# Kernel tuning notes

Hardware: AMD Instinct MI355X
Metric: run time of the kernel (lower is better)

Reference implementation:

```python
"""One inference step of a 1-layer hybrid streaming encoder (parallel head groups, Hymba-style).

Each layer has two sub-layers, each with a pre-RMSNorm and adaLN shift/scale/gate from the
per-sequence conditioning vector c.
  1. Token mixing. One combined input projection. Its columns are split between
     - group A: multi-head latent attention (DeepSeek-V3 style). Low-rank q and kv latents,
       a decoupled shared rotary key, per-head QK RMS-norm, block-causal chunk mask.
     - group B: gated linear attention (GLA). Low-rank sigmoid forget gate with tau=16,
       per-token causal recurrence evaluated in 64-frame blocks, per-head RMS-norm and swish
       output gate.
     The two groups' outputs are concatenated and passed through one output projection.
  2. Channel mixing. A gated ConvFFN: up-projection, then a causal depthwise width-3
     convolution over positions on the activation branch, then GELU times the linear gate
     branch, then the down-projection.

Inputs
  x_prompt (BATCH,SEQ,D_MODEL), x_sample (DEC_BATCH,DEC_SEQ,D_MODEL)
  c_prompt (BATCH,D_MODEL), c_sample (DEC_BATCH,D_MODEL)
  cache_ckv (DEPTH,DEC_BATCH,PAST_LEN,MLA_KV_RANK): normalised kv latents of the past frames
  cache_kpe (DEPTH,DEC_BATCH,PAST_LEN,MLA_ROPE): raw (un-rotated) shared rotary keys
  state_gla (DEPTH,DEC_BATCH,GLA_HEADS,GLA_DK,GLA_DV): GLA recurrent state
  state_ffn_conv (DEPTH,DEC_BATCH,CONV_W-1,FFN_DIM): last up-projected rows of the ConvFFN
  followed by the per-layer weights (leading DEPTH axis).

Returns the tuple
  (y_prompt (BATCH,SEQ,D_MODEL), y_sample (DEC_BATCH,DEC_SEQ,D_MODEL),
   ckv_prompt (DEPTH,BATCH,SEQ,MLA_KV_RANK), kpe_prompt (DEPTH,BATCH,SEQ,MLA_ROPE),
   gla_prompt (DEPTH,BATCH,GLA_HEADS,GLA_DK,GLA_DV), conv_prompt (DEPTH,BATCH,CONV_W-1,FFN_DIM),
   ckv_sample (DEPTH,DEC_BATCH,DEC_SEQ,MLA_KV_RANK), kpe_sample (DEPTH,DEC_BATCH,DEC_SEQ,MLA_ROPE),
   gla_sample (DEPTH,DEC_BATCH,GLA_HEADS,GLA_DK,GLA_DV), conv_sample (DEPTH,DEC_BATCH,CONV_W-1,FFN_DIM))
"""
import jax, jax.numpy as jnp
from jax import lax

D_MODEL = 1024
BATCH = 8
SEQ = 8192
DEPTH = 1
DEC_BATCH = 8
DEC_SEQ = 64
PAST_LEN = 1024

CHUNK = 64
Q_BLOCK = 128
MLA_HEADS = 8
MLA_NOPE = 64
MLA_ROPE = 32
MLA_QK = MLA_NOPE + MLA_ROPE
MLA_V = 64
MLA_Q_RANK = 384
MLA_KV_RANK = 256
ROPE_THETA = 10000.0
GLA_HEADS = 4
GLA_DK = 64
GLA_DV = 128
GLA_GATE_RANK = 16
GLA_TAU = 16.0
MIX_WIDTH = MLA_HEADS * MLA_V + GLA_HEADS * GLA_DV
FFN_DIM = 2816
CONV_W = 3
EPS = 1e-6
COL_SIZES = (MLA_Q_RANK, MLA_KV_RANK, MLA_ROPE, GLA_HEADS * GLA_DK, GLA_HEADS * GLA_DK,
             GLA_HEADS * GLA_DV, GLA_GATE_RANK, GLA_HEADS * GLA_DV)
IN_COLS = (MLA_Q_RANK + MLA_KV_RANK + MLA_ROPE + 2 * GLA_HEADS * GLA_DK
           + GLA_HEADS * GLA_DV + GLA_GATE_RANK + GLA_HEADS * GLA_DV)


def _rms(x, g):
    xf = x.astype(jnp.float32)
    y = xf * lax.rsqrt(jnp.mean(xf * xf, axis=-1, keepdims=True) + EPS)
    return (y * g.astype(jnp.float32)).astype(x.dtype)


def _rope(x, pos):
    half = MLA_ROPE // 2
    inv = 1.0 / (ROPE_THETA ** (jnp.arange(half, dtype=jnp.float32) / half))
    ang = pos.astype(jnp.float32)[:, None] * inv[None, :]
    cos = jnp.cos(ang)[None, :, None, :]
    sin = jnp.sin(ang)[None, :, None, :]
    xr = x[..., MLA_NOPE:].astype(jnp.float32)
    x1, x2 = xr[..., :half], xr[..., half:]
    rot = jnp.concatenate([x1 * cos - x2 * sin, x2 * cos + x1 * sin], axis=-1).astype(x.dtype)
    return jnp.concatenate([x[..., :MLA_NOPE], rot], axis=-1)


def _split_cols(p):
    out, o = [], 0
    for n in COL_SIZES:
        out.append(p[..., o:o + n])
        o += n
    return out


def _adaln(c, w_ada, b_ada):
    return jnp.split(jax.nn.silu(c) @ w_ada + b_ada, 6, axis=-1)


def _modulate(x, g, shift, scale):
    return _rms(x, g) * (1.0 + scale[:, None, :]) + shift[:, None, :]


def _mla_queries(q_lat, pos, g_qa, w_uq, g_qn):
    B, L, _ = q_lat.shape
    q = (_rms(q_lat, g_qa) @ w_uq).reshape(B, L, MLA_HEADS, MLA_QK)
    return _rope(_rms(q, g_qn), pos)


def _mla_keys(ckv, kpe, pos, w_ukv, g_kn):
    B, L, _ = ckv.shape
    kv = (ckv @ w_ukv).reshape(B, L, MLA_HEADS, MLA_NOPE + MLA_V)
    k_nope, v = kv[..., :MLA_NOPE], kv[..., MLA_NOPE:]
    k_pe = jnp.broadcast_to(kpe[:, :, None, :], (B, L, MLA_HEADS, MLA_ROPE)).astype(k_nope.dtype)
    k = jnp.concatenate([k_nope, k_pe], axis=-1)
    return _rope(_rms(k, g_kn), pos), v


def _attend(q, k, v, q_pos, k_pos):
    s = jnp.einsum('bqhd,bkhd->bhqk', q, k, preferred_element_type=jnp.float32) * (MLA_QK ** -0.5)
    visible = (k_pos[None, :] // CHUNK) <= (q_pos[:, None] // CHUNK)
    s = jnp.where(visible[None, None], s, jnp.finfo(jnp.float32).min)
    p = jax.nn.softmax(s, axis=-1).astype(v.dtype)
    return jnp.einsum('bhqk,bkhd->bqhd', p, v)


def _gla_log_forget(g_lr, w_a2, b_a2):
    z = (g_lr @ w_a2 + b_a2).astype(jnp.float32)
    return jax.nn.log_sigmoid(z) / GLA_TAU


def _gla_chunk(q, k, v, lg, s0):
    q, k, v = (t.astype(jnp.float32) for t in (q, k, v))
    L = q.shape[2]
    b = jnp.cumsum(lg, axis=2)
    causal = jnp.tril(jnp.ones((L, L), dtype=bool))
    diff = b[:, :, :, None, :] - b[:, :, None, :, :]
    decay = jnp.exp(jnp.where(causal[None, None, :, :, None], diff, -jnp.inf))
    a = jnp.einsum('bhid,bhjd,bhijd->bhij', q, k, decay)
    o = (jnp.einsum('bhij,bhje->bhie', a, v)
         + jnp.einsum('bhid,bhde->bhie', q * jnp.exp(b), s0))
    b_last = b[:, :, -1, :]
    s = (jnp.exp(b_last)[..., None] * s0
         + jnp.einsum('bhjd,bhje->bhde', k * jnp.exp(b_last[:, :, None, :] - b), v))
    return o, s


def _conv_ffn(h, hist, p):
    L = h.shape[1]
    a, g = jnp.split(h @ p['w_up'], 2, axis=-1)
    a_ext = jnp.concatenate([hist.astype(a.dtype), a], axis=1)
    conv = p['b_conv']
    for j in range(CONV_W):
        conv = conv + p['w_conv'][j] * a_ext[:, j:j + L]
    y = (jax.nn.gelu(conv) * g) @ p['w_down']
    return y, a_ext[:, L:]


def _mixer_inputs(x, c, p):
    B, L, _ = x.shape
    mods = _adaln(c, p['w_ada'], p['b_ada'])
    h = _modulate(x, p['g_norm1'], mods[0], mods[1])
    q_lat, kv_lat, kpe, gq, gk, gv, g_lr, og = _split_cols(h @ p['w_in'])
    ckv = _rms(kv_lat, p['g_kva'])
    gla = (gq.reshape(B, L, GLA_HEADS, GLA_DK) * (GLA_DK ** -0.5),
           gk.reshape(B, L, GLA_HEADS, GLA_DK),
           gv.reshape(B, L, GLA_HEADS, GLA_DV),
           _gla_log_forget(g_lr, p['w_a2'], p['b_a2']).reshape(B, L, GLA_HEADS, GLA_DK))
    return mods, q_lat, ckv, kpe, gla, og


def _layer_out(x, o_mla, o_gla, og, mods, conv_hist, p):
    B, L, _ = x.shape
    o_gla = _rms(o_gla.astype(x.dtype), p['g_gla']) * jax.nn.silu(og.reshape(B, L, GLA_HEADS, GLA_DV))
    mixed = jnp.concatenate([o_mla.reshape(B, L, MLA_HEADS * MLA_V),
                             o_gla.reshape(B, L, GLA_HEADS * GLA_DV)], axis=-1) @ p['w_out']
    x = x + mods[2][:, None, :] * mixed
    h = _modulate(x, p['g_norm2'], mods[3], mods[4])
    f, new_hist = _conv_ffn(h, conv_hist, p)
    return x + mods[5][:, None, :] * f, new_hist


def _layer_prompt(x, c, p):
    B, L, _ = x.shape
    pos = jnp.arange(L, dtype=jnp.int32)
    mods, q_lat, ckv, kpe, (gq, gk, gv, lg), og = _mixer_inputs(x, c, p)
    q = _mla_queries(q_lat, pos, p['g_qa'], p['w_uq'], p['g_qn'])
    k, v = _mla_keys(ckv, kpe, pos, p['w_ukv'], p['g_kn'])
    nb = L // Q_BLOCK
    q_blocks = q.reshape(B, nb, Q_BLOCK, MLA_HEADS, MLA_QK).swapaxes(0, 1)
    pos_blocks = pos.reshape(nb, Q_BLOCK)
    o_mla = lax.map(lambda blk: _attend(blk[0], k, v, blk[1], pos), (q_blocks, pos_blocks))
    o_mla = o_mla.swapaxes(0, 1).reshape(B, L, MLA_HEADS, MLA_V)
    nc = L // CHUNK
    to_blocks = lambda t: t.reshape(B, nc, CHUNK, GLA_HEADS, t.shape[-1]).transpose(1, 0, 3, 2, 4)
    s0 = jnp.zeros((B, GLA_HEADS, GLA_DK, GLA_DV), jnp.float32)

    def step(s, blk):
        o_b, s_new = _gla_chunk(blk[0], blk[1], blk[2], blk[3], s)
        return s_new, o_b

    s_fin, o_gla = lax.scan(step, s0, (to_blocks(gq), to_blocks(gk), to_blocks(gv), to_blocks(lg)))
    o_gla = o_gla.transpose(1, 0, 3, 2, 4).reshape(B, L, GLA_HEADS, GLA_DV)
    hist0 = jnp.zeros((B, CONV_W - 1, FFN_DIM), x.dtype)
    y, new_hist = _layer_out(x, o_mla, o_gla, og, mods, hist0, p)
    return y, ckv, kpe, s_fin, new_hist


def _layer_sample(x, c, cache_ckv, cache_kpe, s_gla, conv_hist, p):
    B, T, _ = x.shape
    P = cache_ckv.shape[1]
    q_pos = P + jnp.arange(T, dtype=jnp.int32)
    k_pos = jnp.arange(P + T, dtype=jnp.int32)
    mods, q_lat, ckv, kpe, (gq, gk, gv, lg), og = _mixer_inputs(x, c, p)
    q = _mla_queries(q_lat, q_pos, p['g_qa'], p['w_uq'], p['g_qn'])
    ckv_all = jnp.concatenate([cache_ckv.astype(ckv.dtype), ckv], axis=1)
    kpe_all = jnp.concatenate([cache_kpe.astype(kpe.dtype), kpe], axis=1)
    k, v = _mla_keys(ckv_all, kpe_all, k_pos, p['w_ukv'], p['g_kn'])
    o_mla = _attend(q, k, v, q_pos, k_pos)
    hd = lambda t: t.transpose(0, 2, 1, 3)
    o_gla, s_new = _gla_chunk(hd(gq), hd(gk), hd(gv), hd(lg), s_gla.astype(jnp.float32))
    o_gla = o_gla.transpose(0, 2, 1, 3)
    y, new_hist = _layer_out(x, o_mla, o_gla, og, mods, conv_hist, p)
    return y, ckv, kpe, s_new, new_hist


def setup_inputs(seed: int = 0) -> dict:
    key = jax.random.key(seed)
    ks = list(jax.random.split(key, 32))

    def nrm(i, shape, s=1.0):
        return jax.random.normal(ks[i], shape, jnp.float32) * s

    def gain(i, n):
        return 1.0 + nrm(i, (DEPTH, n), 0.02)

    return {
        'x_prompt': nrm(0, (BATCH, SEQ, D_MODEL)),
        'x_sample': nrm(1, (DEC_BATCH, DEC_SEQ, D_MODEL)),
        'c_prompt': nrm(2, (BATCH, D_MODEL)),
        'c_sample': nrm(3, (DEC_BATCH, D_MODEL)),
        'cache_ckv': nrm(4, (DEPTH, DEC_BATCH, PAST_LEN, MLA_KV_RANK)),
        'cache_kpe': nrm(5, (DEPTH, DEC_BATCH, PAST_LEN, MLA_ROPE)),
        'state_gla': nrm(6, (DEPTH, DEC_BATCH, GLA_HEADS, GLA_DK, GLA_DV)),
        'state_ffn_conv': nrm(7, (DEPTH, DEC_BATCH, CONV_W - 1, FFN_DIM)),
        'w_ada': nrm(8, (DEPTH, D_MODEL, 6 * D_MODEL), 0.5 * D_MODEL ** -0.5),
        'b_ada': nrm(9, (DEPTH, 6 * D_MODEL), 0.02),
        'g_norm1': gain(10, D_MODEL),
        'w_in': nrm(11, (DEPTH, D_MODEL, IN_COLS), D_MODEL ** -0.5),
        'g_qa': gain(12, MLA_Q_RANK),
        'w_uq': nrm(13, (DEPTH, MLA_Q_RANK, MLA_HEADS * MLA_QK), MLA_Q_RANK ** -0.5),
        'g_qn': gain(14, MLA_QK),
        'g_kva': gain(15, MLA_KV_RANK),
        'w_ukv': nrm(16, (DEPTH, MLA_KV_RANK, MLA_HEADS * (MLA_NOPE + MLA_V)), MLA_KV_RANK ** -0.5),
        'g_kn': gain(17, MLA_QK),
        'w_a2': nrm(18, (DEPTH, GLA_GATE_RANK, GLA_HEADS * GLA_DK), GLA_GATE_RANK ** -0.5),
        'b_a2': nrm(19, (DEPTH, GLA_HEADS * GLA_DK), 0.1),
        'g_gla': gain(20, GLA_DV),
        'w_out': nrm(21, (DEPTH, MIX_WIDTH, D_MODEL), MIX_WIDTH ** -0.5),
        'g_norm2': gain(22, D_MODEL),
        'w_up': nrm(23, (DEPTH, D_MODEL, 2 * FFN_DIM), D_MODEL ** -0.5),
        'w_conv': nrm(24, (DEPTH, CONV_W, FFN_DIM), CONV_W ** -0.5),
        'b_conv': nrm(25, (DEPTH, FFN_DIM), 0.02),
        'w_down': nrm(26, (DEPTH, FFN_DIM, D_MODEL), FFN_DIM ** -0.5),
    }


def reference(x_prompt, x_sample, c_prompt, c_sample, cache_ckv, cache_kpe, state_gla, state_ffn_conv,
              w_ada, b_ada, g_norm1, w_in, g_qa, w_uq, g_qn, g_kva, w_ukv, g_kn, w_a2, b_a2, g_gla,
              w_out, g_norm2, w_up, w_conv, b_conv, w_down):
    yp, ys = x_prompt, x_sample
    ckv_p, kpe_p, gla_p, conv_p = [], [], [], []
    ckv_s, kpe_s, gla_s, conv_s = [], [], [], []
    for l in range(DEPTH):
        p = {'w_ada': w_ada[l], 'b_ada': b_ada[l], 'g_norm1': g_norm1[l], 'w_in': w_in[l],
             'g_qa': g_qa[l], 'w_uq': w_uq[l], 'g_qn': g_qn[l], 'g_kva': g_kva[l],
             'w_ukv': w_ukv[l], 'g_kn': g_kn[l], 'w_a2': w_a2[l], 'b_a2': b_a2[l],
             'g_gla': g_gla[l], 'w_out': w_out[l], 'g_norm2': g_norm2[l], 'w_up': w_up[l],
             'w_conv': w_conv[l], 'b_conv': b_conv[l], 'w_down': w_down[l]}
        yp, a, b, s, h = _layer_prompt(yp, c_prompt, p)
        ckv_p.append(a); kpe_p.append(b); gla_p.append(s); conv_p.append(h)
        ys, a, b, s, h = _layer_sample(ys, c_sample, cache_ckv[l], cache_kpe[l], state_gla[l],
                                       state_ffn_conv[l], p)
        ckv_s.append(a); kpe_s.append(b); gla_s.append(s); conv_s.append(h)
    return (yp, ys, jnp.stack(ckv_p), jnp.stack(kpe_p), jnp.stack(gla_p), jnp.stack(conv_p),
            jnp.stack(ckv_s), jnp.stack(kpe_s), jnp.stack(gla_s), jnp.stack(conv_s))
```

## Files before the change

kernel.hip:

```cpp
#include <hip/hip_runtime.h>
#include <hip/hip_cooperative_groups.h>
#include <cstdio>
namespace cg = cooperative_groups;

typedef unsigned short u16;
typedef unsigned int u32;
using bf16x8 = __attribute__((ext_vector_type(8))) short;
using f32x4 = __attribute__((ext_vector_type(4))) float;
using f32x16 = __attribute__((ext_vector_type(16))) float;
typedef __bf16 bf2_t __attribute__((ext_vector_type(2)));
typedef float fl2_t __attribute__((ext_vector_type(2)));
#define DI __device__ __forceinline__

constexpr int NTOK = 66048;
constexpr int NPTOK = 65536;
constexpr int G3ROWS = 74240;
constexpr int PROJ_LD = 2224;
constexpr int C_KV = 384, C_KPE = 640, C_GQ = 672, C_GK = 928, C_GV = 1184, C_LR = 1696, C_OG = 1712;
constexpr float EPS = 1e-6f;

constexpr size_t O_Y = 0;
constexpr size_t O_CKVP = 67108864 + 524288;
constexpr size_t O_KPEP = O_CKVP + 16777216;
constexpr size_t O_GLAP = O_KPEP + 2097152;
constexpr size_t O_CONVP = O_GLAP + 262144;
constexpr size_t O_CKVS = O_CONVP + 45056;
constexpr size_t O_KPES = O_CKVS + 131072;
constexpr size_t O_GLAS = O_KPES + 16384;
constexpr size_t O_CONVS = O_GLAS + 262144;

constexpr size_t al256(size_t x) { return (x + 255) & ~size_t(255); }
constexpr size_t W_MODS = 0;
constexpr size_t W_ROPE = W_MODS + al256(16 * 6144 * 4);
constexpr size_t W_WIN = W_ROPE + al256(8192 * 16 * 8);
constexpr size_t W_WUQ = W_WIN + al256((size_t)2304 * 1024 * 2);
constexpr size_t W_WUKV = W_WUQ + al256((size_t)1024 * 384 * 2);
constexpr size_t W_WOUT = W_WUKV + al256((size_t)1024 * 256 * 2);
constexpr size_t W_WUP = W_WOUT + al256((size_t)1024 * 1024 * 2);
constexpr size_t W_WDN = W_WUP + al256((size_t)5632 * 1024 * 2);
constexpr size_t W_KPE = W_WDN + al256((size_t)1024 * 2816 * 2);
constexpr size_t W_DBUF = W_KPE + al256((size_t)G3ROWS * 32 * 4);
constexpr size_t W_H = W_DBUF + al256((size_t)4096 * 64 * 4);
constexpr size_t W_RA = W_H + al256((size_t)NTOK * 1024 * 2);
constexpr size_t W_PROJ = W_RA;
constexpr size_t W_QN = W_PROJ + al256((size_t)NTOK * PROJ_LD * 2);
constexpr size_t W_CKVB = W_QN + al256((size_t)NTOK * 384 * 2);
constexpr size_t W_RA_END = W_CKVB + al256((size_t)G3ROWS * 256 * 2);
constexpr size_t W_ACT = W_RA;
constexpr size_t W_RB = W_RA_END;
constexpr size_t W_QF = W_RB;
constexpr size_t W_KF = W_QF + al256((size_t)NTOK * 768 * 2);
constexpr size_t W_VTP = W_KF + al256((size_t)8 * G3ROWS * 96 * 2);
constexpr size_t W_VTS = W_VTP + al256((size_t)64 * 64 * 8192 * 2);
constexpr size_t W_RB_END = W_VTS + al256((size_t)64 * 64 * 1088 * 2);
constexpr size_t W_X1 = W_RB;
constexpr size_t W_U = W_RB_END;
constexpr size_t W_FIRST = W_U;
constexpr size_t W_LAST = W_FIRST + al256((size_t)1032 * 2 * 2816 * 2 * 4);
constexpr size_t W_END = W_U + (size_t)4096 * 8192 * 4;
static_assert(W_ACT + (size_t)NTOK * 2816 * 2 <= W_RA_END, "act alias");
static_assert(W_X1 + (size_t)NTOK * 1024 * 4 <= W_RB_END, "x1 alias");
static_assert(W_LAST + (size_t)1032 * 2 * 2816 * 4 <= W_END, "first/last alias");
static_assert(W_END <= (size_t)1073741824, "workspace");

struct P {
  const float *x_prompt, *x_sample, *c_prompt, *c_sample, *cache_ckv, *cache_kpe, *state_gla, *state_conv;
  const float *w_ada, *b_ada, *g_norm1, *w_in, *g_qa, *w_uq, *g_qn, *g_kva, *w_ukv, *g_kn, *w_a2, *b_a2, *g_gla,
      *w_out, *g_norm2, *w_up, *w_conv, *b_conv, *w_down;
  float* out;
  char* ws;
};

DI u32 pack2(float a, float b) { fl2_t v = {a, b}; bf2_t r = __builtin_convertvector(v, bf2_t); return __builtin_bit_cast(u32, r); }
DI float bflo(u32 u) { return __uint_as_float(u << 16); }
DI float bfhi(u32 u) { return __uint_as_float(u & 0xffff0000u); }
DI float wave_sum(float v) {
#pragma unroll
  for (int o = 32; o > 0; o >>= 1) v += __shfl_xor(v, o);
  return v;
}
DI int tok_seq(int r) { return r < NPTOK ? (r >> 13) : 8 + ((r - NPTOK) >> 6); }
DI int tok_pos(int r) { return r < NPTOK ? (r & 8191) : 1024 + ((r - NPTOK) & 63); }
DI int tok_g3row(int r) { return r < NPTOK ? r : NPTOK + ((r - NPTOK) >> 6) * 1088 + 1024 + ((r - NPTOK) & 63); }
DI const float* x_row(const P& p, int r) { return r < NPTOK ? p.x_prompt + (size_t)r * 1024 : p.x_sample + (size_t)(r - NPTOK) * 1024; }
DI float silu_f(float x) { return x / (1.f + __expf(-x)); }
DI float gelu_tanh(float x) {
  float x2 = x * x;
  float w = x * (-2.302208198f - 0.1029432397f * x2);
  return x * __builtin_amdgcn_rcpf(1.f + __builtin_amdgcn_exp2f(w));
}
DI void unpack8(uint4 v, float* d) {
  d[0] = bflo(v.x); d[1] = bfhi(v.x); d[2] = bflo(v.y); d[3] = bfhi(v.y);
  d[4] = bflo(v.z); d[5] = bfhi(v.z); d[6] = bflo(v.w); d[7] = bfhi(v.w);
}

DI void ph0_mods(const P& p, int unit, float* sm) {
  const int t = threadIdx.x;
  for (int i = t; i < 16 * 1024; i += 512) {
    int s = i >> 10, k = i & 1023;
    float c = (s < 8) ? p.c_prompt[s * 1024 + k] : p.c_sample[(s - 8) * 1024 + k];
    sm[k * 16 + s] = c / (1.f + expf(-c));
  }
  __syncthreads();
  const int col = unit * 64 + (t & 63), kq = t >> 6;
  float acc[16];
#pragma unroll
  for (int s = 0; s < 16; ++s) acc[s] = 0.f;
  for (int k = kq * 128; k < kq * 128 + 128; ++k) {
    float w = p.w_ada[(size_t)k * 6144 + col];
    const float4* sp = (const float4*)(sm + k * 16);
    float4 a0 = sp[0], a1 = sp[1], a2 = sp[2], a3 = sp[3];
    acc[0] += a0.x * w; acc[1] += a0.y * w; acc[2] += a0.z * w; acc[3] += a0.w * w;
    acc[4] += a1.x * w; acc[5] += a1.y * w; acc[6] += a1.z * w; acc[7] += a1.w * w;
    acc[8] += a2.x * w; acc[9] += a2.y * w; acc[10] += a2.z * w; acc[11] += a2.w * w;
    acc[12] += a3.x * w; acc[13] += a3.y * w; acc[14] += a3.z * w; acc[15] += a3.w * w;
  }
  __syncthreads();
#pragma unroll
  for (int s = 0; s < 16; ++s) sm[(kq * 16 + s) * 64 + (t & 63)] = acc[s];
  __syncthreads();
  float* mods = (float*)(p.ws + W_MODS);
  for (int i = t; i < 16 * 64; i += 512) {
    int s = i >> 6, c = i & 63;
    float v = p.b_ada[unit * 64 + c];
#pragma unroll
    for (int q = 0; q < 8; ++q) v += sm[(q * 16 + s) * 64 + c];
    mods[s * 6144 + unit * 64 + c] = v;
  }
  __syncthreads();
}

DI void ph0_transpose(const float* __restrict__ W, int K, int N, u16* __restrict__ Wt, int mode, int kt, int nt, float* sm) {
  const int t = threadIdx.x;
  const int n0 = nt * 64, k0 = kt * 64;
  int src0, nvalid = 64;
  if (mode == 0) { src0 = n0; nvalid = N - n0; }
  else if (mode == 1) { int h = n0 >> 7, c = n0 & 127; src0 = h * 96 + c; nvalid = 96 - c; }
  else { int j = n0 >> 7, c = n0 & 127; src0 = (c < 64) ? j * 64 : 2816 + j * 64; }
  const int col = t & 63;
#pragma unroll
  for (int i = 0; i < 8; ++i) {
    int k = (t >> 6) + 8 * i;
    float v = (col < nvalid) ? W[(size_t)(k0 + k) * N + src0 + col] : 0.f;
    sm[k * 65 + col] = v;
  }
  __syncthreads();
  {
    int id = t, n = id >> 3, kc = id & 7;
    const float* s = sm + (kc * 8) * 65 + n;
    uint4 o;
    o.x = pack2(s[0], s[65]); o.y = pack2(s[130], s[195]); o.z = pack2(s[260], s[325]); o.w = pack2(s[390], s[455]);
    *(uint4*)(Wt + (size_t)(n0 + n) * K + k0 + kc * 8) = o;
  }
  __syncthreads();
}

DI void phase0(const P& p, char* smem) {
  float* sm = (float*)smem;
  const int t = threadIdx.x;
  constexpr int U_MODS = 96, U_WIN = 576, U_WUQ = 96, U_WUKV = 64, U_WOUT = 256, U_WUP = 1408, U_WDN = 704, U_CKV = 128, U_KPE = 16, U_ROPE = 8;
  constexpr int TOTAL = U_MODS + U_WIN + U_WUQ + U_WUKV + U_WOUT + U_WUP + U_WDN + U_CKV + U_KPE + U_ROPE;
  for (int u0 = blockIdx.x; u0 < TOTAL; u0 += gridDim.x) {
    int u = u0;
    if (u < U_MODS) { ph0_mods(p, u, sm); continue; }
    u -= U_MODS;
    if (u < U_WIN) { ph0_transpose(p.w_in, 1024, 2224, (u16*)(p.ws + W_WIN), 0, u / 36, u % 36, sm); continue; }
    u -= U_WIN;
    if (u < U_WUQ) { ph0_transpose(p.w_uq, 384, 768, (u16*)(p.ws + W_WUQ), 1, u / 16, u % 16, sm); continue; }
    u -= U_WUQ;
    if (u < U_WUKV) { ph0_transpose(p.w_ukv, 256, 1024, (u16*)(p.ws + W_WUKV), 0, u / 16, u % 16, sm); continue; }
    u -= U_WUKV;
    if (u < U_WOUT) { ph0_transpose(p.w_out, 1024, 1024, (u16*)(p.ws + W_WOUT), 0, u / 16, u % 16, sm); continue; }
    u -= U_WOUT;
    if (u < U_WUP) { ph0_transpose(p.w_up, 1024, 5632, (u16*)(p.ws + W_WUP), 2, u / 88, u % 88, sm); continue; }
    u -= U_WUP;
    if (u < U_WDN) { ph0_transpose(p.w_down, 2816, 1024, (u16*)(p.ws + W_WDN), 0, u / 16, u % 16, sm); continue; }
    u -= U_WDN;
    if (u < U_CKV) {
      u16* ckvb = (u16*)(p.ws + W_CKVB);
#pragma unroll
      for (int i = 0; i < 4; ++i) {
        int id = t + 512 * i;
        int row = u * 64 + (id >> 5), c8 = id & 31;
        int sb = row >> 10, pp = row & 1023;
        const float4* src = (const float4*)(p.cache_ckv + (size_t)row * 256 + c8 * 8);
        float4 a = src[0], b = src[1];
        uint4 o = {pack2(a.x, a.y), pack2(a.z, a.w), pack2(b.x, b.y), pack2(b.z, b.w)};
        *(uint4*)(ckvb + (size_t)(NPTOK + sb * 1088 + pp) * 256 + c8 * 8) = o;
      }
      continue;
    }
    u -= U_CKV;
    if (u < U_KPE) {
      float* kpa = (float*)(p.ws + W_KPE);
#pragma unroll
      for (int i = 0; i < 8; ++i) {
        int id = t + 512 * i;
        int row = u * 512 + (id >> 3), c4 = id & 7;
        int sb = row >> 10, pp = row & 1023;
        float4 v = *(const float4*)(p.cache_kpe + (size_t)row * 32 + c4 * 4);
        *(float4*)(kpa + (size_t)(NPTOK + sb * 1088 + pp) * 32 + c4 * 4) = v;
      }
      continue;
    }
    u -= U_KPE;
    {
      float2* rope = (float2*)(p.ws + W_ROPE);
      for (int i = 0; i < 32; ++i) {
        int e = u * 16384 + i * 512 + t;
        int pos = e >> 4, idx = e & 15;
        int q = idx >> 2, r = idx & 3;
        float base = (r == 0) ? 1.f : (r == 1) ? 0.5623413251903491f : (r == 2) ? 0.31622776601683794f : 0.1778279410038923f;
        float sc = (q == 0) ? 1.f : (q == 1) ? 0.1f : (q == 2) ? 0.01f : 0.001f;
        float inv = base * sc;
        float ang = (float)pos * inv;
        double rev = (double)ang * 0.15915494309189535;
        rev -= floor(rev);
        float fr = (float)rev;
        rope[e] = make_float2(__builtin_amdgcn_cosf(fr), __builtin_amdgcn_sinf(fr));
      }
    }
  }
}

DI void prenorm_phase(const P& p, bool from_x1, const float* __restrict__ g, int shift_idx, int scale_idx) {
  const int lane = threadIdx.x & 63, wave = threadIdx.x >> 6;
  const float* mods = (const float*)(p.ws + W_MODS);
  u16* hb = (u16*)(p.ws + W_H);
  const float* x1 = (const float*)(p.ws + W_X1);
  for (int r = blockIdx.x * 8 + wave; r < NTOK; r += gridDim.x * 8) {
    const float* xr = from_x1 ? x1 + (size_t)r * 1024 : x_row(p, r);
    const int s = tok_seq(r);
    float4 v[4];
    float ss = 0.f;
#pragma unroll
    for (int i = 0; i < 4; ++i) {
      v[i] = ((const float4*)xr)[lane + 64 * i];
      ss += v[i].x * v[i].x + v[i].y * v[i].y + v[i].z * v[i].z + v[i].w * v[i].w;
    }
    ss = wave_sum(ss);
    const float rstd = rsqrtf(ss * (1.f / 1024.f) + EPS);
#pragma unroll
    for (int i = 0; i < 4; ++i) {
      int col = (lane + 64 * i) * 4;
      float4 gg = *(const float4*)(g + col);
      float4 sc = *(const float4*)(mods + s * 6144 + scale_idx * 1024 + col);
      float4 sh = *(const float4*)(mods + s * 6144 + shift_idx * 1024 + col);
      float a = v[i].x * rstd * gg.x * (1.f + sc.x) + sh.x;
      float b = v[i].y * rstd * gg.y * (1.f + sc.y) + sh.y;
      float c = v[i].z * rstd * gg.z * (1.f + sc.z) + sh.z;
      float d = v[i].w * rstd * gg.w * (1.f + sc.w) + sh.w;
      uint2 o = {pack2(a, b), pack2(c, d)};
      *(uint2*)(hb + (size_t)r * 1024 + col) = o;
    }
  }
}

constexpr int LDSK = 72;
constexpr int CTS = 132;

template <int MODE = 0, class Epi>
DI void gemm_phase(const u16* __restrict__ A, int lda, const u16* __restrict__ Bt, int K, int mtiles, int ntiles, const Epi& epi,
                   char* smem, int rot) {
  constexpr int GLK = 64;
  u16* As = (u16*)smem;
  u16* Bs = As + 2 * 256 * GLK;
  const int t = threadIdx.x, lane = t & 63, wave = t >> 6, wr = wave >> 2, wc = wave & 3;
  const int fr = lane & 15, fq = lane >> 4;
  const int nk = K >> 6;
  const int total = mtiles * ntiles;
  const int G = gridDim.x;
  const int srow = t >> 3, skc = (t & 7) * 8;
  const int swc = ((t & 7) ^ ((srow >> 1) & 7)) * 8;
  const int fsw = (fr >> 1) & 7;
  const int ro0 = ((fq ^ fsw) * 8), ro1 = (((fq ^ fsw) ^ 4) * 8);
  const int bb = ((int)blockIdx.x - (rot % G) + G) % G;
  const bool swz = ((G & 7) == 0);
  const int chunk = G >> 3;
  for (int r = 0; r * G < total; ++r) {
    const int item = swz ? ((r * 8 + (bb & 7)) * chunk + (bb >> 3)) : (r * G + bb);
    if (item >= total) continue;
    const int band = item / (8 * ntiles), rem = item - band * 8 * ntiles;
    const int bhgt = min(8, mtiles - band * 8);
    const int nt = rem / bhgt, mt = band * 8 + (rem - nt * bhgt);
    const u16* Ag = A + (size_t)(mt * 256) * lda;
    const u16* Bg = Bt + (size_t)(nt * 256) * K;
    const int voa = srow * lda + swc, vob = srow * K + swc;
    f32x4 acc[8][4];
#pragma unroll
    for (int i = 0; i < 8; ++i)
#pragma unroll
      for (int j = 0; j < 4; ++j) acc[i][j] = f32x4{0.f, 0.f, 0.f, 0.f};
    char* const la = (char*)As + t * 16;
    char* const lb = (char*)Bs + t * 16;
#define GLDS16(gp, lp) __builtin_amdgcn_global_load_lds((const unsigned*)(gp), (unsigned*)(lp), 16, 0, 0)
#pragma unroll
    for (int i = 0; i < 4; ++i) {
      GLDS16(Ag + (size_t)(64 * i) * lda + voa, la + i * 8192);
      GLDS16(Bg + (size_t)(64 * i) * K + vob, lb + i * 8192);
    }
    __syncthreads();
    for (int kt = 0; kt < nk; ++kt) {
      const bool more = (MODE == 2) ? false : (kt + 1 < nk);
      if (more) {
        const u16* ag = Ag + (kt + 1) * 64;
        const u16* bg = Bg + (kt + 1) * 64;
        const int bo = ((kt + 1) & 1) * 32768;
#pragma unroll
        for (int i = 0; i < 4; ++i) {
          GLDS16(ag + (size_t)(64 * i) * lda + voa, la + bo + i * 8192);
          GLDS16(bg + (size_t)(64 * i) * K + vob, lb + bo + i * 8192);
        }
      }
      __builtin_amdgcn_sched_barrier(0);
      const u16* as = As + (kt & 1) * 256 * GLK + (wr * 128 + fr) * GLK;
      const u16* bs = Bs + (kt & 1) * 256 * GLK + (wc * 64 + fr) * GLK;
      bf16x8 bc[4], bn[4], ac[2], an[2];
#pragma unroll
      for (int j = 0; j < 4; ++j) bc[j] = *(const bf16x8*)(bs + j * 16 * GLK + ro0);
#pragma unroll
      for (int i = 0; i < 2; ++i) ac[i] = *(const bf16x8*)(as + i * 16 * GLK + ro0);
#pragma unroll
      for (int g = 0; g < 8; ++g) {
        const int ih = g & 3;
        if (g < 7) {
          const int gn = g + 1;
#pragma unroll
          for (int i = 0; i < 2; ++i) an[i] = *(const bf16x8*)(as + ((gn & 3) * 2 + i) * 16 * GLK + ((gn >> 2) ? ro1 : ro0));
        }
        if (g == 3) {
#pragma unroll
          for (int j = 0; j < 4; ++j) bn[j] = *(const bf16x8*)(bs + j * 16 * GLK + ro1);
        }
#pragma unroll
        for (int i = 0; i < 2; ++i)
#pragma unroll
          for (int j = 0; j < 4; ++j) acc[ih * 2 + i][j] = __builtin_amdgcn_mfma_f32_16x16x32_bf16(bc[j], ac[i], acc[ih * 2 + i][j], 0, 0, 0);
        __builtin_amdgcn_sched_barrier(0);
        ac[0] = an[0]; ac[1] = an[1];
        if (g == 3) {
#pragma unroll
          for (int j = 0; j < 4; ++j) bc[j] = bn[j];
        }
      }
      __syncthreads();
    }
    if (MODE != 0) {
      float sum = 0.f;
#pragma unroll
      for (int i = 0; i < 8; ++i)
#pragma unroll
        for (int j = 0; j < 4; ++j) sum += acc[i][j][0] + acc[i][j][1] + acc[i][j][2] + acc[i][j][3];
      if (sum == 123456.789f) ((float*)smem)[t] = sum;
      continue;
    }
#pragma unroll
    for (int bj = 0; bj < 2; ++bj) {
      if ((wc >> 1) == bj) {
        float* cw = (float*)smem + wr * (128 * CTS) + fr * CTS + (wc & 1) * 64 + fq * 4;
#pragma unroll
        for (int i = 0; i < 8; ++i)
#pragma unroll
          for (int j = 0; j < 4; ++j) *(f32x4*)(cw + i * 16 * CTS + j * 16) = acc[i][j];
      }
      __syncthreads();
      {
        int te = t;
        asm volatile("" : "+v"(te));
        const float* Ce = (const float*)smem + (te >> 8) * (128 * CTS);
        epi(mt * 2 + (te >> 8), nt * 2 + bj, Ce, te & 255);
      }
      __syncthreads();
    }
  }
}

struct EpiProj {
  u16* proj;
  DI void operator()(int mt, int nt, const float* Ct, const int t) const {
#pragma unroll 2
    for (int i = 0; i < 8; ++i) {
      int id = t + 256 * i, row = id >> 4, c8 = id & 15;
      int col = nt * 128 + c8 * 8;
      if (col < PROJ_LD) {
        const float* c = Ct + row * CTS + c8 * 8;
        float4 a = *(const float4*)c, b = *(const float4*)(c + 4);
        uint4 o = {pack2(a.x, a.y), pack2(a.z, a.w), pack2(b.x, b.y), pack2(b.z, b.w)};
        *(uint4*)(proj + (size_t)(mt * 128 + row) * PROJ_LD + col) = o;
      }
    }
  }
};

struct EpiQ {
  u16* Qf; const float* g_qn; const float2* rope;
  DI void operator()(int mt, int nt, const float* Ct, const int t) const {
    const int row = t >> 1, half = t & 1;
    const int r = mt * 128 + row;
    const float QS = 0.14724445f;
    const float* c = Ct + row * CTS + half * 48;
    float ss = 0.f;
#pragma unroll 4
    for (int i = 0; i < 12; ++i) {
      float4 x = *(const float4*)(c + 4 * i);
      ss += x.x * x.x + x.y * x.y + x.z * x.z + x.w * x.w;
    }
    ss += __shfl_xor(ss, 1);
    const float rs = rsqrtf(ss * (1.f / 96.f) + EPS) * QS;
    u16* dst = Qf + ((size_t)r * 8 + nt) * 96 + half * 48;
    const float* g = g_qn + half * 48;
    const int nplain = half ? 2 : 6;
#pragma unroll 1
    for (int i = 0; i < nplain; ++i) {
      float4 x0 = *(const float4*)(c + 8 * i), x1 = *(const float4*)(c + 8 * i + 4);
      float4 g0 = *(const float4*)(g + 8 * i), g1 = *(const float4*)(g + 8 * i + 4);
      uint4 o = {pack2(x0.x * rs * g0.x, x0.y * rs * g0.y), pack2(x0.z * rs * g0.z, x0.w * rs * g0.w),
                 pack2(x1.x * rs * g1.x, x1.y * rs * g1.y), pack2(x1.z * rs * g1.z, x1.w * rs * g1.w)};
      *(uint4*)(dst + 8 * i) = o;
    }
    if (half) {
      const int pos = tok_pos(r);
#pragma unroll 1
      for (int mg = 0; mg < 4; ++mg) {
        float o1[4], o2[4];
#pragma unroll
        for (int m = 0; m < 4; ++m) {
          const int mm = mg * 4 + m;
          float n1 = c[16 + mm] * rs * g_qn[64 + mm], n2 = c[32 + mm] * rs * g_qn[80 + mm];
          float2 cs = rope[pos * 16 + mm];
          o1[m] = n1 * cs.x - n2 * cs.y;
          o2[m] = n2 * cs.x + n1 * cs.y;
        }
        *(uint2*)(dst + 16 + mg * 4) = uint2{pack2(o1[0], o1[1]), pack2(o1[2], o1[3])};
        *(uint2*)(dst + 32 + mg * 4) = uint2{pack2(o2[0], o2[1]), pack2(o2[2], o2[3])};
      }
    }
  }
};

struct EpiKV {
  u16* Kf; u16* VtP; u16* VtS; const float* kpe_all; const float* g_kn; const float2* rope;
  DI void operator()(int mt, int nt, const float* Ct, const int t) const {
    const int row = t >> 1, half = t & 1;
    const int r = mt * 128 + row;
    int seq, pos;
    if (r < NPTOK) { seq = r >> 13; pos = r & 8191; } else { int rr = r - NPTOK; seq = 8 + rr / 1088; pos = rr - (seq - 8) * 1088; }
    u16* dst = Kf + ((size_t)nt * G3ROWS + r) * 96;
    const float* c = Ct + row * CTS;
    const float* kp = kpe_all + (size_t)r * 32;
    float ss = 0.f;
    if (half == 0) {
#pragma unroll 4
      for (int i = 0; i < 16; ++i) {
        float4 x = *(const float4*)(c + 4 * i);
        ss += x.x * x.x + x.y * x.y + x.z * x.z + x.w * x.w;
      }
    } else {
#pragma unroll 4
      for (int i = 0; i < 8; ++i) {
        float4 x = *(const float4*)(kp + 4 * i);
        ss += x.x * x.x + x.y * x.y + x.z * x.z + x.w * x.w;
      }
    }
    ss += __shfl_xor(ss, 1);
    const float rs = rsqrtf(ss * (1.f / 96.f) + EPS);
    if (half == 0) {
#pragma unroll 1
      for (int i = 0; i < 8; ++i) {
        float4 x0 = *(const float4*)(c + 8 * i), x1 = *(const float4*)(c + 8 * i + 4);
        float4 g0 = *(const float4*)(g_kn + 8 * i), g1 = *(const float4*)(g_kn + 8 * i + 4);
        uint4 o = {pack2(x0.x * rs * g0.x, x0.y * rs * g0.y), pack2(x0.z * rs * g0.z, x0.w * rs * g0.w),
                   pack2(x1.x * rs * g1.x, x1.y * rs * g1.y), pack2(x1.z * rs * g1.z, x1.w * rs * g1.w)};
        *(uint4*)(dst + 8 * i) = o;
      }
    } else {
#pragma unroll 1
      for (int mg = 0; mg < 4; ++mg) {
        float o1[4], o2[4];
#pragma unroll
        for (int m = 0; m < 4; ++m) {
          const int mm = mg * 4 + m;
          float n1 = kp[mm] * rs * g_kn[64 + mm], n2 = kp[16 + mm] * rs * g_kn[80 + mm];
          float2 cs = rope[pos * 16 + mm];
          o1[m] = n1 * cs.x - n2 * cs.y;
          o2[m] = n2 * cs.x + n1 * cs.y;
        }
        *(uint2*)(dst + 64 + mg * 4) = uint2{pack2(o1[0], o1[1]), pack2(o1[2], o1[3])};
        *(uint2*)(dst + 80 + mg * 4) = uint2{pack2(o2[0], o2[1]), pack2(o2[2], o2[3])};
      }
    }
#pragma unroll 1
    for (int i = 0; i < 4; ++i) {
      int id = t + 256 * i, rg = id & 15, vd = id >> 4;
      int r0 = mt * 128 + rg * 8;
      const float* c = Ct + (rg * 8) * CTS + 64 + vd;
      uint4 o = {pack2(c[0], c[CTS]), pack2(c[2 * CTS], c[3 * CTS]), pack2(c[4 * CTS], c[5 * CTS]), pack2(c[6 * CTS], c[7 * CTS])};
      u16* d;
      if (r0 < NPTOK) { int sq = r0 >> 13, p0 = r0 & 8191; d = VtP + ((size_t)((sq * 8 + nt) * 64 + vd)) * 8192 + p0; }
      else { int rr = r0 - NPTOK; int sb = rr / 1088; int p0 = rr - sb * 1088; d = VtS + ((size_t)((sb * 8 + nt) * 64 + vd)) * 1088 + p0; }
      *(uint4*)d = o;
    }
  }
};

struct EpiRes {
  const P* pp; const float* src_x1; float* dst; const float* mods; int gate_idx;
  DI void operator()(int mt, int nt, const float* Ct, const int t) const {
#pragma unroll 4
    for (int i = 0; i < 16; ++i) {
      int id = t + 256 * i, row = id >> 5, c4 = id & 31;
      int r = mt * 128 + row, col = nt * 128 + c4 * 4;
      int s = tok_seq(r);
      float4 a = *(const float4*)(Ct + row * CTS + c4 * 4);
      const float* sr = src_x1 ? src_x1 + (size_t)r * 1024 : x_row(*pp, r);
      float4 xv = *(const float4*)(sr + col);
      float4 g = *(const float4*)(mods + s * 6144 + gate_idx * 1024 + col);
      float4 o = {xv.x + g.x * a.x, xv.y + g.y * a.y, xv.z + g.z * a.z, xv.w + g.w * a.w};
      *(float4*)(dst + (size_t)r * 1024 + col) = o;
    }
  }
};

struct EpiUp {
  u16* act; float* first; float* last; const float* w_conv; const float* b_conv; float* out;
  DI void operator()(int mt, int nt, const float* Ct, const int t) const {
    const int cp = t & 31, rgp = t >> 5;
    const int ch = nt * 64 + 2 * cp;
    const float2 w0 = *(const float2*)(w_conv + ch), w1 = *(const float2*)(w_conv + 2816 + ch), w2 = *(const float2*)(w_conv + 5632 + ch);
    const float2 bb = *(const float2*)(b_conv + ch);
    const int rbase = rgp * 16;
    float2 am2 = {0.f, 0.f}, am1 = {0.f, 0.f};
    if ((rbase & 63) != 0) {
      am2 = *(const float2*)(Ct + (rbase - 2) * CTS + 2 * cp);
      am1 = *(const float2*)(Ct + (rbase - 1) * CTS + 2 * cp);
    }
#pragma unroll 1
    for (int rr = 0; rr < 16; ++rr) {
      const int row = rbase + rr;
      const float2 a = *(const float2*)(Ct + row * CTS + 2 * cp);
      const float2 g = *(const float2*)(Ct + row * CTS + 64 + 2 * cp);
      const int r = mt * 128 + row, sr = row & 63, seg = r >> 6;
      if (sr >= 2) {
        float c0 = bb.x + w0.x * am2.x + w1.x * am1.x + w2.x * a.x;
        float c1 = bb.y + w0.y * am2.y + w1.y * am1.y + w2.y * a.y;
        *(u32*)(act + (size_t)r * 2816 + ch) = pack2(gelu_tanh(c0) * g.x, gelu_tanh(c1) * g.y);
      } else {
        float4 o = {a.x, g.x, a.y, g.y};
        *(float4*)(first + ((size_t)(seg * 2 + sr) * 2816 + ch) * 2) = o;
      }
      if (sr >= 62) {
        *(float2*)(last + (size_t)(seg * 2 + (sr - 62)) * 2816 + ch) = a;
        if (seg >= 1024) *(float2*)(out + O_CONVS + (size_t)((seg - 1024) * 2 + (sr - 62)) * 2816 + ch) = a;
        else if ((seg & 127) == 127) *(float2*)(out + O_CONVP + (size_t)((seg >> 7) * 2 + (sr - 62)) * 2816 + ch) = a;
      }
      am2 = am1; am1 = a;
    }
  }
};

DI void rowlocal_phase(const P& p) {
  const int lane = threadIdx.x & 63, wave = threadIdx.x >> 6;
  const u16* proj = (const u16*)(p.ws + W_PROJ);
  u16* qn = (u16*)(p.ws + W_QN);
  u16* ckvb = (u16*)(p.ws + W_CKVB);
  float* kpa = (float*)(p.ws + W_KPE);
  for (int r = blockIdx.x * 8 + wave; r < NTOK; r += gridDim.x * 8) {
    const u16* pr = proj + (size_t)r * PROJ_LD;
    const u32* pq = (const u32*)(pr + lane * 6);
    u32 q0 = pq[0], q1 = pq[1], q2 = pq[2];
    uint2 kv = *(const uint2*)(pr + C_KV + lane * 4);
    float qv[6] = {bflo(q0), bfhi(q0), bflo(q1), bfhi(q1), bflo(q2), bfhi(q2)};
    float kk[4] = {bflo(kv.x), bfhi(kv.x), bflo(kv.y), bfhi(kv.y)};
    float sq = 0.f, sk = 0.f;
#pragma unroll
    for (int i = 0; i < 6; ++i) sq += qv[i] * qv[i];
#pragma unroll
    for (int i = 0; i < 4; ++i) sk += kk[i] * kk[i];
    sq = wave_sum(sq); sk = wave_sum(sk);
    const float rq = rsqrtf(sq * (1.f / 384.f) + EPS), rk = rsqrtf(sk * (1.f / 256.f) + EPS);
    u32* dq = (u32*)(qn + (size_t)r * 384 + lane * 6);
    const float* gq = p.g_qa + lane * 6;
    dq[0] = pack2(qv[0] * rq * gq[0], qv[1] * rq * gq[1]);
    dq[1] = pack2(qv[2] * rq * gq[2], qv[3] * rq * gq[3]);
    dq[2] = pack2(qv[4] * rq * gq[4], qv[5] * rq * gq[5]);
    float4 gk = *(const float4*)(p.g_kva + lane * 4);
    float4 cv = {kk[0] * rk * gk.x, kk[1] * rk * gk.y, kk[2] * rk * gk.z, kk[3] * rk * gk.w};
    float* co = (r < NPTOK) ? p.out + O_CKVP + (size_t)r * 256 : p.out + O_CKVS + (size_t)(r - NPTOK) * 256;
    *(float4*)(co + lane * 4) = cv;
    const int g3 = tok_g3row(r);
    uint2 cb = {pack2(cv.x, cv.y), pack2(cv.z, cv.w)};
    *(uint2*)(ckvb + (size_t)g3 * 256 + lane * 4) = cb;
    if (lane < 32) {
      float kp = __uint_as_float(((u32)pr[C_KPE + lane]) << 16);
      float* ko = (r < NPTOK) ? p.out + O_KPEP + (size_t)r * 32 : p.out + O_KPES + (size_t)(r - NPTOK) * 32;
      ko[lane] = kp;
      kpa[(size_t)g3 * 32 + lane] = kp;
    }
  }
}

constexpr int GS = 68;
DI void gla_prep(const P& p, const u16* proj, int r0, int h, float* sV, float* sS) {
  const int t = threadIdx.x & 255;
  if (t < 128) {
    int row = t >> 1, hf = t & 1;
    uint4 v = *(const uint4*)(proj + (size_t)(r0 + row) * PROJ_LD + C_LR + hf * 8);
    unpack8(v, sV + row * 16 + hf * 8);
  }
#pragma unroll
  for (int i = 0; i < 4; ++i) {
    int id = t + 256 * i, rr = id >> 6, d = id & 63;
    sV[1024 + id] = p.w_a2[rr * 256 + h * 64 + d];
  }
  __syncthreads();
  {
    const int d = t & 63, tg = t >> 6;
    float wv[16];
#pragma unroll
    for (int rr = 0; rr < 16; ++rr) wv[rr] = sV[1024 + rr * 64 + d];
    const float bb = p.b_a2[h * 64 + d];
    for (int tt = 0; tt < 16; ++tt) {
      const int tk = tg * 16 + tt;
      const float4* gp = (const float4*)(sV + tk * 16);
      float4 g0 = gp[0], g1 = gp[1], g2 = gp[2], g3 = gp[3];
      float z = bb + g0.x * wv[0] + g0.y * wv[1] + g0.z * wv[2] + g0.w * wv[3] + g1.x * wv[4] + g1.y * wv[5] + g1.z * wv[6] + g1.w * wv[7] +
                g2.x * wv[8] + g2.y * wv[9] + g2.z * wv[10] + g2.w * wv[11] + g3.x * wv[12] + g3.y * wv[13] + g3.z * wv[14] + g3.w * wv[15];
      float ls = fminf(z, 0.f) - log1pf(expf(-fabsf(z)));
      sS[tk * GS + d] = ls * (1.f / 16.f);
    }
  }
  __syncthreads();
  if (t < 64) {
    float run = 0.f;
    for (int tk = 0; tk < 64; ++tk) { run += sS[tk * GS + t]; sS[tk * GS + t] = run; }
  }
  __syncthreads();
}

DI void gla_passA(const P& p, int item, char* smem) {
  float* sm = (float*)smem;
  float* sQV = sm;
  float* sV = sm + 4352;
  float* sK = sm + 8704;
  float* sS = sm + 13056;
  const u16* proj = (const u16*)(p.ws + W_PROJ);
  const int t = threadIdx.x & 255;
  int r0, h;
  if (item < 4096) { int ch = item >> 7, c = item & 127; h = ch & 3; r0 = (ch >> 2) * 8192 + c * 64; }
  else { int j = item - 4096; h = j & 3; r0 = NPTOK + (j >> 2) * 64; }
  gla_prep(p, proj, r0, h, sV, sS);
#pragma unroll
  for (int i = 0; i < 8; ++i) {
    int id = t + 256 * i, row = id >> 5, dp = id & 31;
    u32 kk = *(const u32*)(proj + (size_t)(r0 + row) * PROJ_LD + C_GK + h * 64 + dp * 2);
    float bl0 = sS[63 * GS + 2 * dp], bl1 = sS[63 * GS + 2 * dp + 1];
    sK[row * GS + 2 * dp] = bflo(kk) * expf(bl0 - sS[row * GS + 2 * dp]);
    sK[row * GS + 2 * dp + 1] = bfhi(kk) * expf(bl1 - sS[row * GS + 2 * dp + 1]);
  }
  __syncthreads();
#pragma unroll
  for (int i = 0; i < 4; ++i) {
    int id = t + 256 * i, row = id >> 4, ec = id & 15;
    uint4 v = *(const uint4*)(proj + (size_t)(r0 + row) * PROJ_LD + C_GV + h * 128 + ec * 8);
    float f[8];
    unpack8(v, f);
    *(float4*)(sQV + row * 132 + ec * 8) = make_float4(f[0], f[1], f[2], f[3]);
    *(float4*)(sQV + row * 132 + ec * 8 + 4) = make_float4(f[4], f[5], f[6], f[7]);
  }
  __syncthreads();
  const int td = t >> 4, te = t & 15;
  float U[4][8];
#pragma unroll
  for (int a = 0; a < 4; ++a)
#pragma unroll
    for (int b = 0; b < 8; ++b) U[a][b] = 0.f;
#pragma unroll 2
  for (int j = 0; j < 64; ++j) {
    float4 kv = *(const float4*)(sK + j * GS + 4 * td);
    float4 v0 = *(const float4*)(sQV + j * 132 + 4 * te);
    float4 v1 = *(const float4*)(sQV + j * 132 + 64 + 4 * te);
    float kx[4] = {kv.x, kv.y, kv.z, kv.w};
#pragma unroll
    for (int a = 0; a < 4; ++a) {
      U[a][0] += kx[a] * v0.x; U[a][1] += kx[a] * v0.y; U[a][2] += kx[a] * v0.z; U[a][3] += kx[a] * v0.w;
      U[a][4] += kx[a] * v1.x; U[a][5] += kx[a] * v1.y; U[a][6] += kx[a] * v1.z; U[a][7] += kx[a] * v1.w;
    }
  }
  if (item < 4096) {
    float* Ub = (float*)(p.ws + W_U) + (size_t)item * 8192;
    float* db = (float*)(p.ws + W_DBUF) + (size_t)item * 64;
#pragma unroll
    for (int a = 0; a < 4; ++a) {
      int d = 4 * td + a;
      *(float4*)(Ub + d * 128 + 4 * te) = make_float4(U[a][0], U[a][1], U[a][2], U[a][3]);
      *(float4*)(Ub + d * 128 + 64 + 4 * te) = make_float4(U[a][4], U[a][5], U[a][6], U[a][7]);
      if (te == 0) db[d] = expf(sS[63 * GS + d]);
    }
  } else {
    const int j = item - 4096;
    const float* S0 = p.state_gla + (size_t)j * 8192;
    float* So = p.out + O_GLAS + (size_t)j * 8192;
#pragma unroll
    for (int a = 0; a < 4; ++a) {
      int d = 4 * td + a;
      float dec = expf(sS[63 * GS + d]);
      float4 s0 = *(const float4*)(S0 + d * 128 + 4 * te), s1 = *(const float4*)(S0 + d * 128 + 64 + 4 * te);
      *(float4*)(So + d * 128 + 4 * te) = make_float4(dec * s0.x + U[a][0], dec * s0.y + U[a][1], dec * s0.z + U[a][2], dec * s0.w + U[a][3]);
      *(float4*)(So + d * 128 + 64 + 4 * te) = make_float4(dec * s1.x + U[a][4], dec * s1.y + U[a][5], dec * s1.z + U[a][6], dec * s1.w + U[a][7]);
    }
  }
  __syncthreads();
}

DI void gla_passB(const P& p) {
  float* Ub = (float*)(p.ws + W_U);
  const float* db = (const float*)(p.ws + W_DBUF);
  for (int e = blockIdx.x * 512 + threadIdx.x; e < 32 * 8192; e += gridDim.x * 512) {
    const int chain = e >> 13, de = e & 8191, d = de >> 7;
    float S = 0.f;
    float* ub = Ub + (size_t)chain * 128 * 8192 + de;
    const float* dd = db + (size_t)chain * 128 * 64 + d;
#pragma unroll 8
    for (int c = 0; c < 128; ++c) {
      float u = ub[(size_t)c * 8192];
      float dec = dd[c * 64];
      ub[(size_t)c * 8192] = S;
      S = dec * S + u;
    }
    p.out[O_GLAP + e] = S;
  }
}

DI void gla_passC(const P& p, int item, char* smem) {
  float* sm = (float*)smem;
  float* sQ = sm;
  float* sV = sm + 4352;
  float* sK = sm + 8704;
  float* sS = sm + 13056;
  const u16* proj = (const u16*)(p.ws + W_PROJ);
  u16* mix = (u16*)(p.ws + W_H);
  const int t = threadIdx.x & 255;
  int r0, h;
  const float* Ssrc;
  if (item < 4096) { int ch = item >> 7, c = item & 127; h = ch & 3; r0 = (ch >> 2) * 8192 + c * 64; Ssrc = (const float*)(p.ws + W_U) + (size_t)item * 8192; }
  else { int j = item - 4096; h = j & 3; r0 = NPTOK + (j >> 2) * 64; Ssrc = p.state_gla + (size_t)j * 8192; }
  gla_prep(p, proj, r0, h, sV, sS);
#pragma unroll
  for (int i = 0; i < 8; ++i) {
    int id = t + 256 * i, row = id >> 5, dp = id & 31;
    u32 qq = *(const u32*)(proj + (size_t)(r0 + row) * PROJ_LD + C_GQ + h * 64 + dp * 2);
    u32 kk = *(const u32*)(proj + (size_t)(r0 + row) * PROJ_LD + C_GK + h * 64 + dp * 2);
    float b0 = sS[row * GS + 2 * dp], b1 = sS[row * GS + 2 * dp + 1];
    sQ[row * GS + 2 * dp] = bflo(qq) * 0.125f * expf(b0);
    sQ[row * GS + 2 * dp + 1] = bfhi(qq) * 0.125f * expf(b1);
    sK[row * GS + 2 * dp] = bflo(kk) * expf(-b0);
    sK[row * GS + 2 * dp + 1] = bfhi(kk) * expf(-b1);
  }
  __syncthreads();
  const int ti = t >> 4, tj = t & 15;
  float A[4][4];
#pragma unroll
  for (int a = 0; a < 4; ++a)
#pragma unroll
    for (int b = 0; b < 4; ++b) A[a][b] = 0.f;
#pragma unroll 1
  for (int d4 = 0; d4 < 16; ++d4) {
    float4 q[4], k[4];
#pragma unroll
    for (int a = 0; a < 4; ++a) q[a] = *(const float4*)(sQ + (ti + 16 * a) * GS + 4 * d4);
#pragma unroll
    for (int b = 0; b < 4; ++b) k[b] = *(const float4*)(sK + (tj + 16 * b) * GS + 4 * d4);
#pragma unroll
    for (int a = 0; a < 4; ++a)
#pragma unroll
      for (int b = 0; b < 4; ++b) A[a][b] += q[a].x * k[b].x + q[a].y * k[b].y + q[a].z * k[b].z + q[a].w * k[b].w;
  }
  __syncthreads();
#pragma unroll
  for (int a = 0; a < 4; ++a)
#pragma unroll
    for (int b = 0; b < 4; ++b) sK[(ti + 16 * a) * GS + tj + 16 * b] = ((tj + 16 * b) <= (ti + 16 * a)) ? A[a][b] : 0.f;
  float o[2][4][4];
#pragma unroll
  for (int hf = 0; hf < 2; ++hf) {
#pragma unroll
    for (int i = 0; i < 2; ++i) {
      int id = t + 256 * i, row = id >> 3, ec = id & 7;
      uint4 v = *(const uint4*)(proj + (size_t)(r0 + row) * PROJ_LD + C_GV + h * 128 + hf * 64 + ec * 8);
      float f[8];
      unpack8(v, f);
      *(float4*)(sV + row * GS + ec * 8) = make_float4(f[0], f[1], f[2], f[3]);
      *(float4*)(sV + row * GS + ec * 8 + 4) = make_float4(f[4], f[5], f[6], f[7]);
    }
#pragma unroll
    for (int i = 0; i < 4; ++i) {
      int id = t + 256 * i, d = id >> 4, e4 = id & 15;
      *(float4*)(sS + d * GS + e4 * 4) = *(const float4*)(Ssrc + d * 128 + hf * 64 + e4 * 4);
    }
    __syncthreads();
#pragma unroll
    for (int a = 0; a < 4; ++a)
#pragma unroll
      for (int c = 0; c < 4; ++c) o[hf][a][c] = 0.f;
#pragma unroll 1
    for (int j4 = 0; j4 < 16; ++j4) {
      float4 av[4], vv[4];
#pragma unroll
      for (int a = 0; a < 4; ++a) av[a] = *(const float4*)(sK + (ti + 16 * a) * GS + 4 * j4);
#pragma unroll
      for (int b = 0; b < 4; ++b) vv[b] = *(const float4*)(sV + (4 * j4 + b) * GS + 4 * tj);
#pragma unroll
      for (int a = 0; a < 4; ++a) {
        o[hf][a][0] += av[a].x * vv[0].x + av[a].y * vv[1].x + av[a].z * vv[2].x + av[a].w * vv[3].x;
        o[hf][a][1] += av[a].x * vv[0].y + av[a].y * vv[1].y + av[a].z * vv[2].y + av[a].w * vv[3].y;
        o[hf][a][2] += av[a].x * vv[0].z + av[a].y * vv[1].z + av[a].z * vv[2].z + av[a].w * vv[3].z;
        o[hf][a][3] += av[a].x * vv[0].w + av[a].y * vv[1].w + av[a].z * vv[2].w + av[a].w * vv[3].w;
      }
    }
#pragma unroll 1
    for (int d4 = 0; d4 < 16; ++d4) {
      float4 av[4], vv[4];
#pragma unroll
      for (int a = 0; a < 4; ++a) av[a] = *(const float4*)(sQ + (ti + 16 * a) * GS + 4 * d4);
#pragma unroll
      for (int b = 0; b < 4; ++b) vv[b] = *(const float4*)(sS + (4 * d4 + b) * GS + 4 * tj);
#pragma unroll
      for (int a = 0; a < 4; ++a) {
        o[hf][a][0] += av[a].x * vv[0].x + av[a].y * vv[1].x + av[a].z * vv[2].x + av[a].w * vv[3].x;
        o[hf][a][1] += av[a].x * vv[0].y + av[a].y * vv[1].y + av[a].z * vv[2].y + av[a].w * vv[3].y;
        o[hf][a][2] += av[a].x * vv[0].z + av[a].y * vv[1].z + av[a].z * vv[2].z + av[a].w * vv[3].z;
        o[hf][a][3] += av[a].x * vv[0].w + av[a].y * vv[1].w + av[a].z * vv[2].w + av[a].w * vv[3].w;
      }
    }
    __syncthreads();
  }
#pragma unroll
  for (int a = 0; a < 4; ++a) {
    float ss = 0.f;
#pragma unroll
    for (int hf = 0; hf < 2; ++hf)
#pragma unroll
      for (int c = 0; c < 4; ++c) ss += o[hf][a][c] * o[hf][a][c];
    ss += __shfl_xor(ss, 1); ss += __shfl_xor(ss, 2); ss += __shfl_xor(ss, 4); ss += __shfl_xor(ss, 8);
    const float rs = rsqrtf(ss * (1.f / 128.f) + EPS);
    const int r = r0 + ti + 16 * a;
#pragma unroll
    for (int hf = 0; hf < 2; ++hf) {
      const int e = hf * 64 + 4 * tj;
      uint2 og = *(const uint2*)(proj + (size_t)r * PROJ_LD + C_OG + h * 128 + e);
      float4 gg = *(const float4*)(p.g_gla + e);
      float v0 = o[hf][a][0] * rs * gg.x * silu_f(bflo(og.x));
      float v1 = o[hf][a][1] * rs * gg.y * silu_f(bfhi(og.x));
      float v2 = o[hf][a][2] * rs * gg.z * silu_f(bflo(og.y));
      float v3 = o[hf][a][3] * rs * gg.w * silu_f(bfhi(og.y));
      uint2 w = {pack2(v0, v1), pack2(v2, v3)};
      *(uint2*)(mix + (size_t)r * 1024 + 512 + h * 128 + e) = w;
    }
  }
  __syncthreads();
}

constexpr int KST = 104, VST = 68, ABUF = 64 * KST + 64 * VST;
DI void attn_item(const P& p, int seq, int h, int qb, char* smem) {
  const u16* Qf = (const u16*)(p.ws + W_QF);
  const u16* Kf = (const u16*)(p.ws + W_KF);
  u16* mix = (u16*)(p.ws + W_H);
  u16* sm = (u16*)smem;
  const int t = threadIdx.x, lane = t & 63, wave = t >> 6, l31 = lane & 31, hh = lane >> 5;
  int ntiles, mylast, qtok0, Lk;
  const u16 *Kb, *Vb;
  if (seq < 8) {
    ntiles = qb * 8 + 8; mylast = qb * 8 + wave; qtok0 = seq * 8192 + qb * 512 + wave * 64; Lk = 8192;
    Kb = Kf + ((size_t)h * G3ROWS + seq * 8192) * 96;
    Vb = (const u16*)(p.ws + W_VTP) + (size_t)((seq * 8 + h) * 64) * 8192;
  } else {
    ntiles = 17; mylast = (wave == 0) ? 16 : -1; qtok0 = NPTOK + (seq - 8) * 64; Lk = 1088;
    Kb = Kf + ((size_t)h * G3ROWS + NPTOK + (seq - 8) * 1088) * 96;
    Vb = (const u16*)(p.ws + W_VTS) + (size_t)(((seq - 8) * 8 + h) * 64) * 1088;
  }
  bf16x8 qf[2][6];
#pragma unroll
  for (int qt = 0; qt < 2; ++qt)
#pragma unroll
    for (int ks = 0; ks < 6; ++ks) {
      if (mylast >= 0) qf[qt][ks] = *(const bf16x8*)(Qf + ((size_t)(qtok0 + qt * 32 + l31) * 8 + h) * 96 + ks * 16 + hh * 8);
      else qf[qt][ks] = bf16x8{0, 0, 0, 0, 0, 0, 0, 0};
    }
  f32x16 o[2][2];
#pragma unroll
  for (int a = 0; a < 2; ++a)
#pragma unroll
    for (int b = 0; b < 2; ++b)
#pragma unroll
      for (int e = 0; e < 16; ++e) o[a][b][e] = 0.f;
  float lsum[2] = {0.f, 0.f};
  const bool k2 = (t < 256);
  const int kid0 = t, kid1 = k2 ? t + 512 : t;
  const int krow0 = kid0 / 12, krow1 = kid1 / 12;
  const int kso0 = krow0 * KST + (kid0 - krow0 * 12) * 8, kso1 = krow1 * KST + (kid1 - krow1 * 12) * 8;
  const int vd0 = t >> 3, vch = t & 7;
  const int vso0 = 64 * KST + vd0 * VST + vch * 8;
  const u16* vg0 = Vb + (size_t)vd0 * Lk + vch * 8;
  uint4 kr0, kr1, vr0;
  kr0 = *(const uint4*)(Kb + (size_t)kid0 * 8); kr1 = *(const uint4*)(Kb + (size_t)kid1 * 8);
  vr0 = *(const uint4*)vg0;
  *(uint4*)(sm + kso0) = kr0; if (k2) *(uint4*)(sm + kso1) = kr1;
  *(uint2*)(sm + vso0) = uint2{vr0.x, vr0.y}; *(uint2*)(sm + vso0 + 4) = uint2{vr0.z, vr0.w};
  __syncthreads();
  for (int kt = 0; kt < ntiles; ++kt) {
    const bool more = (kt + 1 < ntiles);
    if (more) {
      const u16* kg = Kb + (size_t)(kt + 1) * 64 * 96;
      kr0 = *(const uint4*)(kg + (size_t)kid0 * 8); kr1 = *(const uint4*)(kg + (size_t)kid1 * 8);
      vr0 = *(const uint4*)(vg0 + (kt + 1) * 64);
    }
    __builtin_amdgcn_sched_barrier(0);
    if (kt <= mylast) {
      const u16* Ks = sm + (kt & 1) * ABUF;
      const u16* Vs = Ks + 64 * KST;
#pragma unroll 1
      for (int sub = 0; sub < 2; ++sub) {
        f32x16 s0, s1;
#pragma unroll
        for (int e = 0; e < 16; ++e) { s0[e] = 0.f; s1[e] = 0.f; }
#pragma unroll
        for (int ks = 0; ks < 6; ++ks) {
          bf16x8 kf = *(const bf16x8*)(Ks + (sub * 32 + l31) * KST + ks * 16 + hh * 8);
          s0 = __builtin_amdgcn_mfma_f32_32x32x16_bf16(kf, qf[0][ks], s0, 0, 0, 0);
          s1 = __builtin_amdgcn_mfma_f32_32x32x16_bf16(kf, qf[1][ks], s1, 0, 0, 0);
        }
        uint4 pk0[2], pk1[2];
        {
          float e0[16], e1[16];
#pragma unroll
          for (int e = 0; e < 16; ++e) {
            e0[e] = __builtin_amdgcn_exp2f(s0[e]); e1[e] = __builtin_amdgcn_exp2f(s1[e]);
            lsum[0] += e0[e]; lsum[1] += e1[e];
          }
#pragma unroll
          for (int kk = 0; kk < 2; ++kk) {
            pk0[kk] = uint4{pack2(e0[8 * kk], e0[8 * kk + 1]), pack2(e0[8 * kk + 2], e0[8 * kk + 3]), pack2(e0[8 * kk + 4], e0[8 * kk + 5]), pack2(e0[8 * kk + 6], e0[8 * kk + 7])};
            pk1[kk] = uint4{pack2(e1[8 * kk], e1[8 * kk + 1]), pack2(e1[8 * kk + 2], e1[8 * kk + 3]), pack2(e1[8 * kk + 4], e1[8 * kk + 5]), pack2(e1[8 * kk + 6], e1[8 * kk + 7])};
          }
        }
#pragma unroll
        for (int kk = 0; kk < 2; ++kk) {
          const bf16x8 p0 = __builtin_bit_cast(bf16x8, pk0[kk]);
          const bf16x8 p1 = __builtin_bit_cast(bf16x8, pk1[kk]);
#pragma unroll
          for (int vt = 0; vt < 2; ++vt) {
            const u16* vp = Vs + (vt * 32 + l31) * VST + sub * 32 + kk * 16 + 4 * hh;
            uint2 lo = *(const uint2*)vp, hi = *(const uint2*)(vp + 8);
            const bf16x8 vf = __builtin_bit_cast(bf16x8, uint4{lo.x, lo.y, hi.x, hi.y});
            o[vt][0] = __builtin_amdgcn_mfma_f32_32x32x16_bf16(vf, p0, o[vt][0], 0, 0, 0);
            o[vt][1] = __builtin_amdgcn_mfma_f32_32x32x16_bf16(vf, p1, o[vt][1], 0, 0, 0);
          }
        }
      }
    }
    __builtin_amdgcn_sched_barrier(0);
    if (more) {
      u16* kw = sm + ((kt + 1) & 1) * ABUF;
      *(uint4*)(kw + kso0) = kr0; if (k2) *(uint4*)(kw + kso1) = kr1;
      *(uint2*)(kw + vso0) = uint2{vr0.x, vr0.y}; *(uint2*)(kw + vso0 + 4) = uint2{vr0.z, vr0.w};
    }
    __syncthreads();
  }
  if (mylast >= 0) {
#pragma unroll
    for (int qt = 0; qt < 2; ++qt) {
      float l = lsum[qt] + __shfl_xor(lsum[qt], 32);
      const float inv = 1.f / l;
      const int tok = qtok0 + qt * 32 + l31;
#pragma unroll
      for (int vt = 0; vt < 2; ++vt)
#pragma unroll
        for (int g = 0; g < 4; ++g) {
          const int vd = vt * 32 + 8 * g + 4 * hh;
          uint2 w = {pack2(o[vt][qt][4 * g] * inv, o[vt][qt][4 * g + 1] * inv), pack2(o[vt][qt][4 * g + 2] * inv, o[vt][qt][4 * g + 3] * inv)};
          *(uint2*)(mix + (size_t)tok * 1024 + h * 64 + vd) = w;
        }
    }
  }
}

#ifndef MIX_SUB
#define MIX_SUB 3
#endif
DI void mixer_phase(const P& p, char* smem) {
  const int G = gridDim.x, b = blockIdx.x;
  if (MIX_SUB & 1) {
  for (int round = 0;; ++round) {
    int rank = round * G + ((round & 1) ? (G - 1 - b) : b);
    if (round * G >= 1024) break;
    if (rank < 1024) {
      int qb = 15 - (rank >> 6), bh = rank & 63;
      attn_item(p, bh >> 3, bh & 7, qb, smem);
    }
  }
  for (int it = G - 1 - b; it < 64; it += G) attn_item(p, 8 + (it >> 3), it & 7, 0, smem);
  }
  if (MIX_SUB & 2)
  for (int it = 2 * b + (threadIdx.x >> 8); it < 4128; it += 2 * G) gla_passC(p, it, smem + (threadIdx.x >> 8) * 69632);
}

DI void fixup_phase(const P& p) {
  const float* first = (const float*)(p.ws + W_FIRST);
  const float* last = (const float*)(p.ws + W_LAST);
  u16* act = (u16*)(p.ws + W_ACT);
  for (int e = blockIdx.x * 512 + threadIdx.x; e < 1032 * 2816; e += gridDim.x * 512) {
    const int seg = e / 2816, ch = e - seg * 2816;
    float2 f0 = *(const float2*)(first + ((size_t)(seg * 2 + 0) * 2816 + ch) * 2);
    float2 f1 = *(const float2*)(first + ((size_t)(seg * 2 + 1) * 2816 + ch) * 2);
    float p0 = 0.f, p1 = 0.f;
    if (seg >= 1024) { p0 = p.state_conv[(size_t)((seg - 1024) * 2 + 0) * 2816 + ch]; p1 = p.state_conv[(size_t)((seg - 1024) * 2 + 1) * 2816 + ch]; }
    else if ((seg & 127) != 0) { p0 = last[(size_t)((seg - 1) * 2 + 0) * 2816 + ch]; p1 = last[(size_t)((seg - 1) * 2 + 1) * 2816 + ch]; }
    const float w0 = p.w_conv[ch], w1 = p.w_conv[2816 + ch], w2 = p.w_conv[5632 + ch], bb = p.b_conv[ch];
    float c0 = bb + w0 * p0 + w1 * p1 + w2 * f0.x;
    float c1 = bb + w0 * p1 + w1 * f0.x + w2 * f1.x;
    act[(size_t)(seg * 64) * 2816 + ch] = (u16)(pack2(gelu_tanh(c0) * f0.y, 0.f) & 0xffffu);
    act[(size_t)(seg * 64 + 1) * 2816 + ch] = (u16)(pack2(gelu_tanh(c1) * f1.y, 0.f) & 0xffffu);
  }
}

#ifndef ONLY_PH
#define ONLY_PH -1
#endif
#define PH_EN(n) (ONLY_PH < 0 || ONLY_PH == (n))
__global__ void __launch_bounds__(512, 2) mega(P p, int ph_lo, int ph_hi) {
  __shared__ __attribute__((aligned(16))) char smem[147456];
  cg::grid_group grid = cg::this_grid();
  const float* mods = (const float*)(p.ws + W_MODS);
  const float2* rope = (const float2*)(p.ws + W_ROPE);
#ifndef DUP_PH
#define DUP_PH -1
#endif
#define PHASE(n, ...) if (PH_EN(n) && ph_lo <= (n) && (n) <= ph_hi) { { __VA_ARGS__ } if (DUP_PH == (n)) { __VA_ARGS__ } } if (ph_lo <= (n) && (n) < ph_hi) grid.sync();
  PHASE(0, phase0(p, smem);)
  PHASE(1, prenorm_phase(p, false, p.g_norm1, 0, 1);)
  PHASE(2, { EpiProj e{(u16*)(p.ws + W_PROJ)};
             gemm_phase((const u16*)(p.ws + W_H), 1024, (const u16*)(p.ws + W_WIN), 1024, 258, 9, e, smem, 0); })
  PHASE(3, { rowlocal_phase(p);
             for (int it = 2 * blockIdx.x + (threadIdx.x >> 8); it < 4128; it += 2 * gridDim.x) gla_passA(p, it, smem + (threadIdx.x >> 8) * 69632); })
  PHASE(4, { EpiQ e{(u16*)(p.ws + W_QF), p.g_qn, rope};
             gemm_phase((const u16*)(p.ws + W_QN), 384, (const u16*)(p.ws + W_WUQ), 384, 258, 4, e, smem, 0);
             EpiKV e2{(u16*)(p.ws + W_KF), (u16*)(p.ws + W_VTP), (u16*)(p.ws + W_VTS), (const float*)(p.ws + W_KPE), p.g_kn, rope};
             gemm_phase((const u16*)(p.ws + W_CKVB), 256, (const u16*)(p.ws + W_WUKV), 256, 290, 4, e2, smem, 8);
             gla_passB(p); })
  PHASE(5, mixer_phase(p, smem);)
  PHASE(6, { EpiRes e{&p, nullptr, (float*)(p.ws + W_X1), mods, 2};
             gemm_phase((const u16*)(p.ws + W_H), 1024, (const u16*)(p.ws + W_WOUT), 1024, 258, 4, e, smem, 0); })
  PHASE(7, prenorm_phase(p, true, p.g_norm2, 3, 4);)
#ifndef PROBE_MODE
#define PROBE_MODE 0
#endif
  PHASE(8, { EpiUp e{(u16*)(p.ws + W_ACT), (float*)(p.ws + W_FIRST), (float*)(p.ws + W_LAST), p.w_conv, p.b_conv, p.out};
             if (PROBE_MODE) gemm_phase<PROBE_MODE>((const u16*)(p.ws + W_H), 1024, (const u16*)(p.ws + W_WUP), 1024, 258, 22, e, smem, 0);
             gemm_phase((const u16*)(p.ws + W_H), 1024, (const u16*)(p.ws + W_WUP), 1024, 258, 22, e, smem, 0); })
  PHASE(9, fixup_phase(p);)
  PHASE(10, { EpiRes e{&p, (const float*)(p.ws + W_X1), p.out + O_Y, mods, 5};
              gemm_phase((const u16*)(p.ws + W_ACT), 2816, (const u16*)(p.ws + W_WDN), 2816, 258, 4, e, smem, 0); })
}

extern "C" void kernel_launch(void* const* d_in, const int* in_sizes, int n_in, void* d_out, int out_size, void* d_ws,
                              size_t ws_size, hipStream_t stream) {
  static int grid_blocks = 0;
  if (!grid_blocks) {
    int dev = 0, cus = 0, per_cu = 0;
    hipGetDevice(&dev);
    hipDeviceGetAttribute(&cus, hipDeviceAttributeMultiprocessorCount, dev);
    hipOccupancyMaxActiveBlocksPerMultiprocessor(&per_cu, mega, 512, 0);
    if (per_cu < 1) per_cu = 1;
    if (per_cu > 1) per_cu = 1;
    grid_blocks = cus * per_cu;
  }
  P p{};
  const float** f = (const float**)&p;
  for (int i = 0; i < 27; ++i) f[i] = (const float*)d_in[i];
  p.out = (float*)d_out;
  p.ws = (char*)d_ws;
  int lo = 0, hi = 10;
  void* args[] = {&p, &lo, &hi};
  hipError_t e = hipLaunchCooperativeKernel((void*)mega, dim3(grid_blocks), dim3(512), args, 0, stream);
  if (e != hipSuccess) fprintf(stderr, "cooperative launch failed: %s (grid %d)\n", hipGetErrorString(e), grid_blocks);
}
```

Measured before the change: 4.303 ms.

## Port GLA passes to MFMA with transposed V layout and pipeline MLA attention

```diff
diff --git a/kernel.hip b/kernel.hip
--- a/kernel.hip
+++ b/kernel.hip
@@ -61,7 +61,10 @@
 static_assert(W_ACT + (size_t)NTOK * 2816 * 2 <= W_RA_END, "act alias");
 static_assert(W_X1 + (size_t)NTOK * 1024 * 4 <= W_RB_END, "x1 alias");
 static_assert(W_LAST + (size_t)1032 * 2 * 2816 * 4 <= W_END, "first/last alias");
-static_assert(W_END <= (size_t)1073741824, "workspace");
+constexpr size_t W_GVT = W_END;
+constexpr size_t W_GVTS = W_GVT + (size_t)32 * 128 * 8192 * 2;
+constexpr size_t W_END2 = W_GVTS + (size_t)32 * 128 * 64 * 2;
+static_assert(W_END2 <= (size_t)1073741824, "workspace");
 
 struct P {
   const float *x_prompt, *x_sample, *c_prompt, *c_sample, *cache_ckv, *cache_kpe, *state_gla, *state_conv;
@@ -106,6 +109,7 @@
   float acc[16];
 #pragma unroll
   for (int s = 0; s < 16; ++s) acc[s] = 0.f;
+#pragma unroll 8
   for (int k = kq * 128; k < kq * 128 + 128; ++k) {
     float w = p.w_ada[(size_t)k * 6144 + col];
     const float4* sp = (const float4*)(sm + k * 16);
@@ -376,7 +380,7 @@
 }
 
 struct EpiProj {
-  u16* proj;
+  u16* proj; u16* gvt; u16* gvts;
   DI void operator()(int mt, int nt, const float* Ct, const int t) const {
 #pragma unroll 2
     for (int i = 0; i < 8; ++i) {
@@ -387,6 +391,23 @@
         float4 a = *(const float4*)c, b = *(const float4*)(c + 4);
         uint4 o = {pack2(a.x, a.y), pack2(a.z, a.w), pack2(b.x, b.y), pack2(b.z, b.w)};
         *(uint4*)(proj + (size_t)(mt * 128 + row) * PROJ_LD + col) = o;
+      }
+    }
+    if (nt >= 9 && nt <= 13) {
+#pragma unroll 1
+      for (int i = 0; i < 8; ++i) {
+        int id = t + 256 * i, rg = id & 15, cc = id >> 4;
+        int col = nt * 128 + cc;
+        if (col >= C_GV && col < C_LR) {
+          const int eg = col - C_GV, hd = eg >> 7, e = eg & 127;
+          const float* c = Ct + ((rg >> 1) * 16 + (rg & 1) * 4) * CTS + cc;
+          uint4 o = {pack2(c[0], c[CTS]), pack2(c[2 * CTS], c[3 * CTS]), pack2(c[8 * CTS], c[9 * CTS]), pack2(c[10 * CTS], c[11 * CTS])};
+          const int r0 = mt * 128 + rg * 8;
+          u16* d;
+          if (r0 < NPTOK) d = gvt + ((size_t)(((r0 >> 13) * 4 + hd) * 128 + e)) * 8192 + (r0 & 8191);
+          else { int rr = r0 - NPTOK; d = gvts + ((size_t)(((rr >> 6) * 4 + hd) * 128 + e)) * 64 + (rr & 63); }
+          *(uint4*)d = o;
+        }
       }
     }
   }
@@ -493,8 +514,8 @@
     for (int i = 0; i < 4; ++i) {
       int id = t + 256 * i, rg = id & 15, vd = id >> 4;
       int r0 = mt * 128 + rg * 8;
-      const float* c = Ct + (rg * 8) * CTS + 64 + vd;
-      uint4 o = {pack2(c[0], c[CTS]), pack2(c[2 * CTS], c[3 * CTS]), pack2(c[4 * CTS], c[5 * CTS]), pack2(c[6 * CTS], c[7 * CTS])};
+      const float* c = Ct + ((rg >> 1) * 16 + (rg & 1) * 4) * CTS + 64 + vd;
+      uint4 o = {pack2(c[0], c[CTS]), pack2(c[2 * CTS], c[3 * CTS]), pack2(c[8 * CTS], c[9 * CTS]), pack2(c[10 * CTS], c[11 * CTS])};
       u16* d;
       if (r0 < NPTOK) { int sq = r0 >> 13, p0 = r0 & 8191; d = VtP + ((size_t)((sq * 8 + nt) * 64 + vd)) * 8192 + p0; }
       else { int rr = r0 - NPTOK; int sb = rr / 1088; int p0 = rr - sb * 1088; d = VtS + ((size_t)((sb * 8 + nt) * 64 + vd)) * 1088 + p0; }
@@ -600,6 +621,13 @@
 }
 
 constexpr int GS = 68;
+DI int gperm(int j) {
+  const int blk = (j >> 2) & 3;
+  return (j & ~15) | ((((blk & 1) << 1) | (blk >> 1)) << 2) | (j & 3);
+}
+DI int swz64(int row, int col) {
+  return row * 64 + ((((col >> 3) ^ (row >> 1)) & 7) << 3) + (col & 7);
+}
 DI void gla_prep(const P& p, const u16* proj, int r0, int h, float* sV, float* sS) {
   const int t = threadIdx.x & 255;
   if (t < 128) {
@@ -613,100 +641,100 @@
     sV[1024 + id] = p.w_a2[rr * 256 + h * 64 + d];
   }
   __syncthreads();
+  const int d = t & 63, tg = t >> 6;
   {
-    const int d = t & 63, tg = t >> 6;
     float wv[16];
 #pragma unroll
     for (int rr = 0; rr < 16; ++rr) wv[rr] = sV[1024 + rr * 64 + d];
     const float bb = p.b_a2[h * 64 + d];
+    float run = 0.f;
     for (int tt = 0; tt < 16; ++tt) {
       const int tk = tg * 16 + tt;
       const float4* gp = (const float4*)(sV + tk * 16);
       float4 g0 = gp[0], g1 = gp[1], g2 = gp[2], g3 = gp[3];
       float z = bb + g0.x * wv[0] + g0.y * wv[1] + g0.z * wv[2] + g0.w * wv[3] + g1.x * wv[4] + g1.y * wv[5] + g1.z * wv[6] + g1.w * wv[7] +
                 g2.x * wv[8] + g2.y * wv[9] + g2.z * wv[10] + g2.w * wv[11] + g3.x * wv[12] + g3.y * wv[13] + g3.z * wv[14] + g3.w * wv[15];
-      float ls = fminf(z, 0.f) - log1pf(expf(-fabsf(z)));
-      sS[tk * GS + d] = ls * (1.f / 16.f);
-    }
-  }
-  __syncthreads();
-  if (t < 64) {
-    float run = 0.f;
-    for (int tk = 0; tk < 64; ++tk) { run += sS[tk * GS + t]; sS[tk * GS + t] = run; }
+      float ls = fminf(z, 0.f) - __logf(1.f + __expf(-fabsf(z)));
+      run += ls * (1.f / 16.f);
+      sS[tk * GS + d] = run;
+    }
+    sV[2048 + tg * 64 + d] = run;
+  }
+  __syncthreads();
+  if (tg > 0) {
+    float off = 0.f;
+    for (int q = 0; q < tg; ++q) off += sV[2048 + q * 64 + d];
+    for (int tt = 0; tt < 16; ++tt) sS[(tg * 16 + tt) * GS + d] += off;
   }
   __syncthreads();
 }
 
 DI void gla_passA(const P& p, int item, char* smem) {
   float* sm = (float*)smem;
-  float* sQV = sm;
+  u16* sKT = (u16*)sm;
   float* sV = sm + 4352;
-  float* sK = sm + 8704;
   float* sS = sm + 13056;
   const u16* proj = (const u16*)(p.ws + W_PROJ);
-  const int t = threadIdx.x & 255;
+  const int t = threadIdx.x & 255, lane = t & 63, w = t >> 6, l31 = lane & 31, hh = lane >> 5;
   int r0, h;
-  if (item < 4096) { int ch = item >> 7, c = item & 127; h = ch & 3; r0 = (ch >> 2) * 8192 + c * 64; }
-  else { int j = item - 4096; h = j & 3; r0 = NPTOK + (j >> 2) * 64; }
+  const u16* vT;
+  int vld;
+  if (item < 4096) { int ch = item >> 7, c = item & 127; h = ch & 3; r0 = (ch >> 2) * 8192 + c * 64;
+                     vT = (const u16*)(p.ws + W_GVT) + (size_t)ch * 128 * 8192 + c * 64; vld = 8192; }
+  else { int j = item - 4096; h = j & 3; r0 = NPTOK + (j >> 2) * 64; vT = (const u16*)(p.ws + W_GVTS) + (size_t)j * 128 * 64; vld = 64; }
   gla_prep(p, proj, r0, h, sV, sS);
 #pragma unroll
   for (int i = 0; i < 8; ++i) {
     int id = t + 256 * i, row = id >> 5, dp = id & 31;
     u32 kk = *(const u32*)(proj + (size_t)(r0 + row) * PROJ_LD + C_GK + h * 64 + dp * 2);
     float bl0 = sS[63 * GS + 2 * dp], bl1 = sS[63 * GS + 2 * dp + 1];
-    sK[row * GS + 2 * dp] = bflo(kk) * expf(bl0 - sS[row * GS + 2 * dp]);
-    sK[row * GS + 2 * dp + 1] = bfhi(kk) * expf(bl1 - sS[row * GS + 2 * dp + 1]);
-  }
-  __syncthreads();
-#pragma unroll
-  for (int i = 0; i < 4; ++i) {
-    int id = t + 256 * i, row = id >> 4, ec = id & 15;
-    uint4 v = *(const uint4*)(proj + (size_t)(r0 + row) * PROJ_LD + C_GV + h * 128 + ec * 8);
-    float f[8];
-    unpack8(v, f);
-    *(float4*)(sQV + row * 132 + ec * 8) = make_float4(f[0], f[1], f[2], f[3]);
-    *(float4*)(sQV + row * 132 + ec * 8 + 4) = make_float4(f[4], f[5], f[6], f[7]);
-  }
-  __syncthreads();
-  const int td = t >> 4, te = t & 15;
-  float U[4][8];
-#pragma unroll
-  for (int a = 0; a < 4; ++a)
-#pragma unroll
-    for (int b = 0; b < 8; ++b) U[a][b] = 0.f;
-#pragma unroll 2
-  for (int j = 0; j < 64; ++j) {
-    float4 kv = *(const float4*)(sK + j * GS + 4 * td);
-    float4 v0 = *(const float4*)(sQV + j * 132 + 4 * te);
-    float4 v1 = *(const float4*)(sQV + j * 132 + 64 + 4 * te);
-    float kx[4] = {kv.x, kv.y, kv.z, kv.w};
-#pragma unroll
-    for (int a = 0; a < 4; ++a) {
-      U[a][0] += kx[a] * v0.x; U[a][1] += kx[a] * v0.y; U[a][2] += kx[a] * v0.z; U[a][3] += kx[a] * v0.w;
-      U[a][4] += kx[a] * v1.x; U[a][5] += kx[a] * v1.y; U[a][6] += kx[a] * v1.z; U[a][7] += kx[a] * v1.w;
+    float k0 = bflo(kk) * __expf(bl0 - sS[row * GS + 2 * dp]);
+    float k1 = bfhi(kk) * __expf(bl1 - sS[row * GS + 2 * dp + 1]);
+    u32 pk = pack2(k0, k1);
+    const int pj = gperm(row);
+    sKT[swz64(2 * dp, pj)] = (u16)(pk & 0xffffu);
+    sKT[swz64(2 * dp + 1, pj)] = (u16)(pk >> 16);
+  }
+  bf16x8 af[4];
+  const u16* vrow = vT + (size_t)(32 * w + l31) * vld + 8 * hh;
+#pragma unroll
+  for (int sx = 0; sx < 4; ++sx) af[sx] = *(const bf16x8*)(vrow + 16 * sx);
+  __syncthreads();
+  const f32x16 zero16 = {0.f, 0.f, 0.f, 0.f, 0.f, 0.f, 0.f, 0.f, 0.f, 0.f, 0.f, 0.f, 0.f, 0.f, 0.f, 0.f};
+  f32x16 acc[2];
+#pragma unroll
+  for (int dt = 0; dt < 2; ++dt) {
+    acc[dt] = zero16;
+#pragma unroll
+    for (int sx = 0; sx < 4; ++sx) {
+      const bf16x8 bfg = *(const bf16x8*)(sKT + swz64(32 * dt + l31, 16 * sx + 8 * hh));
+      acc[dt] = __builtin_amdgcn_mfma_f32_32x32x16_bf16(af[sx], bfg, acc[dt], 0, 0, 0);
     }
   }
   if (item < 4096) {
     float* Ub = (float*)(p.ws + W_U) + (size_t)item * 8192;
     float* db = (float*)(p.ws + W_DBUF) + (size_t)item * 64;
 #pragma unroll
-    for (int a = 0; a < 4; ++a) {
-      int d = 4 * td + a;
-      *(float4*)(Ub + d * 128 + 4 * te) = make_float4(U[a][0], U[a][1], U[a][2], U[a][3]);
-      *(float4*)(Ub + d * 128 + 64 + 4 * te) = make_float4(U[a][4], U[a][5], U[a][6], U[a][7]);
-      if (te == 0) db[d] = expf(sS[63 * GS + d]);
-    }
+    for (int dt = 0; dt < 2; ++dt)
+#pragma unroll
+      for (int r = 0; r < 16; ++r) {
+        const int e = 32 * w + (r & 3) + 8 * (r >> 2) + 4 * hh;
+        Ub[e * 64 + 32 * dt + l31] = acc[dt][r];
+      }
+    if (t < 64) db[t] = expf(sS[63 * GS + t]);
   } else {
     const int j = item - 4096;
     const float* S0 = p.state_gla + (size_t)j * 8192;
     float* So = p.out + O_GLAS + (size_t)j * 8192;
 #pragma unroll
-    for (int a = 0; a < 4; ++a) {
-      int d = 4 * td + a;
-      float dec = expf(sS[63 * GS + d]);
-      float4 s0 = *(const float4*)(S0 + d * 128 + 4 * te), s1 = *(const float4*)(S0 + d * 128 + 64 + 4 * te);
-      *(float4*)(So + d * 128 + 4 * te) = make_float4(dec * s0.x + U[a][0], dec * s0.y + U[a][1], dec * s0.z + U[a][2], dec * s0.w + U[a][3]);
-      *(float4*)(So + d * 128 + 64 + 4 * te) = make_float4(dec * s1.x + U[a][4], dec * s1.y + U[a][5], dec * s1.z + U[a][6], dec * s1.w + U[a][7]);
+    for (int dt = 0; dt < 2; ++dt) {
+      const int d = 32 * dt + l31;
+      const float dec = expf(sS[63 * GS + d]);
+#pragma unroll
+      for (int r = 0; r < 16; ++r) {
+        const int e = 32 * w + (r & 3) + 8 * (r >> 2) + 4 * hh;
+        So[d * 128 + e] = dec * S0[d * 128 + e] + acc[dt][r];
+      }
     }
   }
   __syncthreads();
@@ -716,9 +744,9 @@
   float* Ub = (float*)(p.ws + W_U);
   const float* db = (const float*)(p.ws + W_DBUF);
   for (int e = blockIdx.x * 512 + threadIdx.x; e < 32 * 8192; e += gridDim.x * 512) {
-    const int chain = e >> 13, de = e & 8191, d = de >> 7;
+    const int chain = e >> 13, ed = e & 8191, d = ed & 63, ee = ed >> 6;
     float S = 0.f;
-    float* ub = Ub + (size_t)chain * 128 * 8192 + de;
+    float* ub = Ub + (size_t)chain * 128 * 8192 + ed;
     const float* dd = db + (size_t)chain * 128 * 64 + d;
 #pragma unroll 8
     for (int c = 0; c < 128; ++c) {
@@ -727,259 +755,253 @@
       ub[(size_t)c * 8192] = S;
       S = dec * S + u;
     }
-    p.out[O_GLAP + e] = S;
-  }
-}
-
+    p.out[O_GLAP + (size_t)chain * 8192 + d * 128 + ee] = S;
+  }
+}
+
+template <int STOP = 0>
 DI void gla_passC(const P& p, int item, char* smem) {
   float* sm = (float*)smem;
-  float* sQ = sm;
+  u16* sQ = (u16*)sm;
+  u16* sK = (u16*)(sm + 2048);
+  float* red = sm + 4096;
   float* sV = sm + 4352;
-  float* sK = sm + 8704;
   float* sS = sm + 13056;
   const u16* proj = (const u16*)(p.ws + W_PROJ);
   u16* mix = (u16*)(p.ws + W_H);
-  const int t = threadIdx.x & 255;
-  int r0, h;
+  const int t = threadIdx.x & 255, lane = t & 63, w = t >> 6, l31 = lane & 31, hh = lane >> 5;
+  int r0, h, vld;
   const float* Ssrc;
-  if (item < 4096) { int ch = item >> 7, c = item & 127; h = ch & 3; r0 = (ch >> 2) * 8192 + c * 64; Ssrc = (const float*)(p.ws + W_U) + (size_t)item * 8192; }
-  else { int j = item - 4096; h = j & 3; r0 = NPTOK + (j >> 2) * 64; Ssrc = p.state_gla + (size_t)j * 8192; }
+  const u16* vT;
+  const bool prompt = item < 4096;
+  if (prompt) { int ch = item >> 7, c = item & 127; h = ch & 3; r0 = (ch >> 2) * 8192 + c * 64; Ssrc = (const float*)(p.ws + W_U) + (size_t)item * 8192;
+                vT = (const u16*)(p.ws + W_GVT) + (size_t)ch * 128 * 8192 + c * 64; vld = 8192; }
+  else { int j = item - 4096; h = j & 3; r0 = NPTOK + (j >> 2) * 64; Ssrc = p.state_gla + (size_t)j * 8192;
+         vT = (const u16*)(p.ws + W_GVTS) + (size_t)j * 128 * 64; vld = 64; }
   gla_prep(p, proj, r0, h, sV, sS);
+  if (STOP == 1) return;
 #pragma unroll
   for (int i = 0; i < 8; ++i) {
     int id = t + 256 * i, row = id >> 5, dp = id & 31;
     u32 qq = *(const u32*)(proj + (size_t)(r0 + row) * PROJ_LD + C_GQ + h * 64 + dp * 2);
     u32 kk = *(const u32*)(proj + (size_t)(r0 + row) * PROJ_LD + C_GK + h * 64 + dp * 2);
     float b0 = sS[row * GS + 2 * dp], b1 = sS[row * GS + 2 * dp + 1];
-    sQ[row * GS + 2 * dp] = bflo(qq) * 0.125f * expf(b0);
-    sQ[row * GS + 2 * dp + 1] = bfhi(qq) * 0.125f * expf(b1);
-    sK[row * GS + 2 * dp] = bflo(kk) * expf(-b0);
-    sK[row * GS + 2 * dp + 1] = bfhi(kk) * expf(-b1);
-  }
-  __syncthreads();
-  const int ti = t >> 4, tj = t & 15;
-  float A[4][4];
-#pragma unroll
-  for (int a = 0; a < 4; ++a)
-#pragma unroll
-    for (int b = 0; b < 4; ++b) A[a][b] = 0.f;
-#pragma unroll 1
-  for (int d4 = 0; d4 < 16; ++d4) {
-    float4 q[4], k[4];
-#pragma unroll
-    for (int a = 0; a < 4; ++a) q[a] = *(const float4*)(sQ + (ti + 16 * a) * GS + 4 * d4);
-#pragma unroll
-    for (int b = 0; b < 4; ++b) k[b] = *(const float4*)(sK + (tj + 16 * b) * GS + 4 * d4);
-#pragma unroll
-    for (int a = 0; a < 4; ++a)
-#pragma unroll
-      for (int b = 0; b < 4; ++b) A[a][b] += q[a].x * k[b].x + q[a].y * k[b].y + q[a].z * k[b].z + q[a].w * k[b].w;
-  }
-  __syncthreads();
-#pragma unroll
-  for (int a = 0; a < 4; ++a)
-#pragma unroll
-    for (int b = 0; b < 4; ++b) sK[(ti + 16 * a) * GS + tj + 16 * b] = ((tj + 16 * b) <= (ti + 16 * a)) ? A[a][b] : 0.f;
-  float o[2][4][4];
-#pragma unroll
-  for (int hf = 0; hf < 2; ++hf) {
-#pragma unroll
-    for (int i = 0; i < 2; ++i) {
-      int id = t + 256 * i, row = id >> 3, ec = id & 7;
-      uint4 v = *(const uint4*)(proj + (size_t)(r0 + row) * PROJ_LD + C_GV + h * 128 + hf * 64 + ec * 8);
+    float e0 = __expf(b0), e1 = __expf(b1);
+    *(u32*)(sQ + swz64(row, 2 * dp)) = pack2(bflo(qq) * 0.125f * e0, bfhi(qq) * 0.125f * e1);
+    *(u32*)(sK + swz64(row, 2 * dp)) = pack2(bflo(kk) * __expf(-b0), bfhi(kk) * __expf(-b1));
+  }
+  __syncthreads();
+  if (STOP == 2) return;
+  const int it = w & 1, eh = w >> 1;
+  const f32x16 zero16 = {0.f, 0.f, 0.f, 0.f, 0.f, 0.f, 0.f, 0.f, 0.f, 0.f, 0.f, 0.f, 0.f, 0.f, 0.f, 0.f};
+  bf16x8 qfr[4];
+#pragma unroll
+  for (int sx = 0; sx < 4; ++sx) qfr[sx] = *(const bf16x8*)(sQ + swz64(32 * it + l31, 16 * sx + 8 * hh));
+  f32x16 z0 = zero16, z1 = zero16;
+  const u16* v0 = vT + (size_t)(64 * eh + l31) * vld + 8 * hh;
+  const u16* v1 = v0 + (size_t)32 * vld;
+#pragma unroll
+  for (int jt = 0; jt < 2; ++jt) {
+    if (jt <= it) {
+      f32x16 x = zero16;
+#pragma unroll
+      for (int sx = 0; sx < 4; ++sx) {
+        const bf16x8 kfr = *(const bf16x8*)(sK + swz64(32 * jt + l31, 16 * sx + 8 * hh));
+        x = __builtin_amdgcn_mfma_f32_32x32x16_bf16(kfr, qfr[sx], x, 0, 0, 0);
+      }
+      if (jt == it) {
+#pragma unroll
+        for (int r = 0; r < 16; ++r) { const int jr = (r & 3) + 8 * (r >> 2) + 4 * hh; if (jr > l31) x[r] = 0.f; }
+      }
+#pragma unroll
+      for (int sx = 0; sx < 2; ++sx) {
+        const uint4 pk = {pack2(x[8 * sx], x[8 * sx + 1]), pack2(x[8 * sx + 2], x[8 * sx + 3]), pack2(x[8 * sx + 4], x[8 * sx + 5]), pack2(x[8 * sx + 6], x[8 * sx + 7])};
+        const bf16x8 xa = __builtin_bit_cast(bf16x8, pk);
+        const bf16x8 b0 = *(const bf16x8*)(v0 + 32 * jt + 16 * sx);
+        const bf16x8 b1 = *(const bf16x8*)(v1 + 32 * jt + 16 * sx);
+        z0 = __builtin_amdgcn_mfma_f32_32x32x16_bf16(xa, b0, z0, 0, 0, 0);
+        z1 = __builtin_amdgcn_mfma_f32_32x32x16_bf16(xa, b1, z1, 0, 0, 0);
+      }
+    }
+  }
+#pragma unroll
+  for (int sx = 0; sx < 4; ++sx) {
+#pragma unroll
+    for (int et = 0; et < 2; ++et) {
+      const int e = 64 * eh + 32 * et + l31, d0 = 16 * sx + 8 * hh;
       float f[8];
-      unpack8(v, f);
-      *(float4*)(sV + row * GS + ec * 8) = make_float4(f[0], f[1], f[2], f[3]);
-      *(float4*)(sV + row * GS + ec * 8 + 4) = make_float4(f[4], f[5], f[6], f[7]);
-    }
-#pragma unroll
-    for (int i = 0; i < 4; ++i) {
-      int id = t + 256 * i, d = id >> 4, e4 = id & 15;
-      *(float4*)(sS + d * GS + e4 * 4) = *(const float4*)(Ssrc + d * 128 + hf * 64 + e4 * 4);
-    }
-    __syncthreads();
-#pragma unroll
-    for (int a = 0; a < 4; ++a)
-#pragma unroll
-      for (int c = 0; c < 4; ++c) o[hf][a][c] = 0.f;
-#pragma unroll 1
-    for (int j4 = 0; j4 < 16; ++j4) {
-      float4 av[4], vv[4];
-#pragma unroll
-      for (int a = 0; a < 4; ++a) av[a] = *(const float4*)(sK + (ti + 16 * a) * GS + 4 * j4);
-#pragma unroll
-      for (int b = 0; b < 4; ++b) vv[b] = *(const float4*)(sV + (4 * j4 + b) * GS + 4 * tj);
-#pragma unroll
-      for (int a = 0; a < 4; ++a) {
-        o[hf][a][0] += av[a].x * vv[0].x + av[a].y * vv[1].x + av[a].z * vv[2].x + av[a].w * vv[3].x;
-        o[hf][a][1] += av[a].x * vv[0].y + av[a].y * vv[1].y + av[a].z * vv[2].y + av[a].w * vv[3].y;
-        o[hf][a][2] += av[a].x * vv[0].z + av[a].y * vv[1].z + av[a].z * vv[2].z + av[a].w * vv[3].z;
-        o[hf][a][3] += av[a].x * vv[0].w + av[a].y * vv[1].w + av[a].z * vv[2].w + av[a].w * vv[3].w;
-      }
-    }
-#pragma unroll 1
-    for (int d4 = 0; d4 < 16; ++d4) {
-      float4 av[4], vv[4];
-#pragma unroll
-      for (int a = 0; a < 4; ++a) av[a] = *(const float4*)(sQ + (ti + 16 * a) * GS + 4 * d4);
-#pragma unroll
-      for (int b = 0; b < 4; ++b) vv[b] = *(const float4*)(sS + (4 * d4 + b) * GS + 4 * tj);
-#pragma unroll
-      for (int a = 0; a < 4; ++a) {
-        o[hf][a][0] += av[a].x * vv[0].x + av[a].y * vv[1].x + av[a].z * vv[2].x + av[a].w * vv[3].x;
-        o[hf][a][1] += av[a].x * vv[0].y + av[a].y * vv[1].y + av[a].z * vv[2].y + av[a].w * vv[3].y;
-        o[hf][a][2] += av[a].x * vv[0].z + av[a].y * vv[1].z + av[a].z * vv[2].z + av[a].w * vv[3].z;
-        o[hf][a][3] += av[a].x * vv[0].w + av[a].y * vv[1].w + av[a].z * vv[2].w + av[a].w * vv[3].w;
-      }
-    }
-    __syncthreads();
-  }
-#pragma unroll
-  for (int a = 0; a < 4; ++a) {
-    float ss = 0.f;
-#pragma unroll
-    for (int hf = 0; hf < 2; ++hf)
-#pragma unroll
-      for (int c = 0; c < 4; ++c) ss += o[hf][a][c] * o[hf][a][c];
-    ss += __shfl_xor(ss, 1); ss += __shfl_xor(ss, 2); ss += __shfl_xor(ss, 4); ss += __shfl_xor(ss, 8);
-    const float rs = rsqrtf(ss * (1.f / 128.f) + EPS);
-    const int r = r0 + ti + 16 * a;
-#pragma unroll
-    for (int hf = 0; hf < 2; ++hf) {
-      const int e = hf * 64 + 4 * tj;
-      uint2 og = *(const uint2*)(proj + (size_t)r * PROJ_LD + C_OG + h * 128 + e);
-      float4 gg = *(const float4*)(p.g_gla + e);
-      float v0 = o[hf][a][0] * rs * gg.x * silu_f(bflo(og.x));
-      float v1 = o[hf][a][1] * rs * gg.y * silu_f(bfhi(og.x));
-      float v2 = o[hf][a][2] * rs * gg.z * silu_f(bflo(og.y));
-      float v3 = o[hf][a][3] * rs * gg.w * silu_f(bfhi(og.y));
-      uint2 w = {pack2(v0, v1), pack2(v2, v3)};
-      *(uint2*)(mix + (size_t)r * 1024 + 512 + h * 128 + e) = w;
-    }
-  }
-  __syncthreads();
-}
-
-constexpr int KST = 104, VST = 68, ABUF = 64 * KST + 64 * VST;
+      if (prompt) {
+        const float4 a = *(const float4*)(Ssrc + e * 64 + d0), b = *(const float4*)(Ssrc + e * 64 + d0 + 4);
+        f[0] = a.x; f[1] = a.y; f[2] = a.z; f[3] = a.w; f[4] = b.x; f[5] = b.y; f[6] = b.z; f[7] = b.w;
+      } else {
+#pragma unroll
+        for (int q = 0; q < 8; ++q) f[q] = Ssrc[(d0 + q) * 128 + e];
+      }
+      const uint4 pk = {pack2(f[0], f[1]), pack2(f[2], f[3]), pack2(f[4], f[5]), pack2(f[6], f[7])};
+      const bf16x8 sb = __builtin_bit_cast(bf16x8, pk);
+      if (et == 0) z0 = __builtin_amdgcn_mfma_f32_32x32x16_bf16(qfr[sx], sb, z0, 0, 0, 0);
+      else z1 = __builtin_amdgcn_mfma_f32_32x32x16_bf16(qfr[sx], sb, z1, 0, 0, 0);
+    }
+  }
+  float rs[16];
+#pragma unroll
+  for (int r = 0; r < 16; ++r) {
+    float ss = z0[r] * z0[r] + z1[r] * z1[r];
+    ss += __shfl_xor(ss, 1); ss += __shfl_xor(ss, 2); ss += __shfl_xor(ss, 4); ss += __shfl_xor(ss, 8); ss += __shfl_xor(ss, 16);
+    rs[r] = ss;
+  }
+#pragma unroll
+  for (int r = 0; r < 16; ++r)
+    if (l31 == r) red[(32 * it + (r & 3) + 8 * (r >> 2) + 4 * hh) * 2 + eh] = rs[r];
+  __syncthreads();
+  const float g0 = p.g_gla[64 * eh + l31], g1 = p.g_gla[64 * eh + 32 + l31];
+#pragma unroll
+  for (int r = 0; r < 16; ++r) {
+    const int i = 32 * it + (r & 3) + 8 * (r >> 2) + 4 * hh;
+    const float sst = red[i * 2] + red[i * 2 + 1];
+    const float rstd = rsqrtf(sst * (1.f / 128.f) + EPS);
+    const size_t row = (size_t)(r0 + i);
+    const u16* ogp = proj + row * PROJ_LD + C_OG + h * 128 + 64 * eh + l31;
+    u16* mp = mix + row * 1024 + 512 + h * 128 + 64 * eh + l31;
+    const float og0 = __uint_as_float(((u32)ogp[0]) << 16), og1 = __uint_as_float(((u32)ogp[32]) << 16);
+    mp[0] = (u16)(pack2(z0[r] * rstd * g0 * silu_f(og0), 0.f) & 0xffffu);
+    mp[32] = (u16)(pack2(z1[r] * rstd * g1 * silu_f(og1), 0.f) & 0xffffu);
+  }
+  __syncthreads();
+}
+
+constexpr int KTB = 12288, VTB = 8192, ASTG = KTB + VTB;
+#define AGLDS16(gp, lp) __builtin_amdgcn_global_load_lds((const unsigned*)(gp), (unsigned*)(lp), 16, 0, 0)
 DI void attn_item(const P& p, int seq, int h, int qb, char* smem) {
   const u16* Qf = (const u16*)(p.ws + W_QF);
   const u16* Kf = (const u16*)(p.ws + W_KF);
   u16* mix = (u16*)(p.ws + W_H);
-  u16* sm = (u16*)smem;
   const int t = threadIdx.x, lane = t & 63, wave = t >> 6, l31 = lane & 31, hh = lane >> 5;
   int ntiles, mylast, qtok0, Lk;
   const u16 *Kb, *Vb;
   if (seq < 8) {
-    ntiles = qb * 8 + 8; mylast = qb * 8 + wave; qtok0 = seq * 8192 + qb * 512 + wave * 64; Lk = 8192;
+    ntiles = qb * 4 + 4; mylast = qb * 4 + (wave >> 1); qtok0 = seq * 8192 + qb * 256 + wave * 32; Lk = 8192;
     Kb = Kf + ((size_t)h * G3ROWS + seq * 8192) * 96;
     Vb = (const u16*)(p.ws + W_VTP) + (size_t)((seq * 8 + h) * 64) * 8192;
   } else {
-    ntiles = 17; mylast = (wave == 0) ? 16 : -1; qtok0 = NPTOK + (seq - 8) * 64; Lk = 1088;
+    ntiles = 17; mylast = (wave < 2) ? 16 : -1; qtok0 = NPTOK + (seq - 8) * 64 + (wave & 1) * 32; Lk = 1088;
     Kb = Kf + ((size_t)h * G3ROWS + NPTOK + (seq - 8) * 1088) * 96;
     Vb = (const u16*)(p.ws + W_VTS) + (size_t)(((seq - 8) * 8 + h) * 64) * 1088;
   }
-  bf16x8 qf[2][6];
-#pragma unroll
-  for (int qt = 0; qt < 2; ++qt)
+  bf16x8 qf[6];
+#pragma unroll
+  for (int ks = 0; ks < 6; ++ks) {
+    if (mylast >= 0) qf[ks] = *(const bf16x8*)(Qf + ((size_t)(qtok0 + l31) * 8 + h) * 96 + ks * 16 + hh * 8);
+    else qf[ks] = bf16x8{0, 0, 0, 0, 0, 0, 0, 0};
+  }
+  const f32x16 zero16 = {0.f, 0.f, 0.f, 0.f, 0.f, 0.f, 0.f, 0.f, 0.f, 0.f, 0.f, 0.f, 0.f, 0.f, 0.f, 0.f};
+  f32x16 o0 = zero16, o1 = zero16;
+  float lsum = 0.f;
+  const bool k2 = (t < 256);
+  const int kid1 = k2 ? t + 512 : t;
+  const int kr0 = t / 12, kp0 = t - kr0 * 12, kr1 = kid1 / 12, kp1 = kid1 - kr1 * 12;
+  const int kg0 = kr0 * 96 + ((kp0 & ~3) | ((kp0 & 3) ^ ((kr0 >> 2) & 3))) * 8;
+  const int kg1 = kr1 * 96 + ((kp1 & ~3) | ((kp1 & 3) ^ ((kr1 >> 2) & 3))) * 8;
+  const int vd0 = t >> 3;
+  const u16* vg0 = Vb + (size_t)vd0 * Lk + (((t & 7) ^ ((vd0 >> 1) & 7)) * 8);
+  char* const lk0 = smem + t * 16;
+  char* const lk1 = smem + kid1 * 16;
+  char* const lv0 = smem + KTB + t * 16;
+  const int kx = (l31 >> 2) & 3;
+  const int koe = l31 * 96 + ((hh ^ kx) * 8), koo = l31 * 96 + (((2 + hh) ^ kx) * 8);
+  const int vsw = (l31 >> 1) & 7;
+#pragma unroll
+  for (int i = 0; i < 3; ++i) {
+    const u16* kg = Kb + (size_t)i * 6144;
+    AGLDS16(kg + kg0, lk0 + i * ASTG);
+    if (k2) AGLDS16(kg + kg1, lk1 + i * ASTG);
+    AGLDS16(vg0 + i * 64, lv0 + i * ASTG);
+  }
+  __syncthreads();
+  f32x16 sc = zero16;
+  bf16x8 kfA[6], kfB[6];
+#pragma unroll
+  for (int ks = 0; ks < 6; ++ks) { kfA[ks] = bf16x8{0, 0, 0, 0, 0, 0, 0, 0}; kfB[ks] = kfA[ks]; }
+  if (mylast >= 0) {
+    const u16* Ks = (const u16*)smem;
 #pragma unroll
     for (int ks = 0; ks < 6; ++ks) {
-      if (mylast >= 0) qf[qt][ks] = *(const bf16x8*)(Qf + ((size_t)(qtok0 + qt * 32 + l31) * 8 + h) * 96 + ks * 16 + hh * 8);
-      else qf[qt][ks] = bf16x8{0, 0, 0, 0, 0, 0, 0, 0};
-    }
-  f32x16 o[2][2];
-#pragma unroll
-  for (int a = 0; a < 2; ++a)
-#pragma unroll
-    for (int b = 0; b < 2; ++b)
-#pragma unroll
-      for (int e = 0; e < 16; ++e) o[a][b][e] = 0.f;
-  float lsum[2] = {0.f, 0.f};
-  const bool k2 = (t < 256);
-  const int kid0 = t, kid1 = k2 ? t + 512 : t;
-  const int krow0 = kid0 / 12, krow1 = kid1 / 12;
-  const int kso0 = krow0 * KST + (kid0 - krow0 * 12) * 8, kso1 = krow1 * KST + (kid1 - krow1 * 12) * 8;
-  const int vd0 = t >> 3, vch = t & 7;
-  const int vso0 = 64 * KST + vd0 * VST + vch * 8;
-  const u16* vg0 = Vb + (size_t)vd0 * Lk + vch * 8;
-  uint4 kr0, kr1, vr0;
-  kr0 = *(const uint4*)(Kb + (size_t)kid0 * 8); kr1 = *(const uint4*)(Kb + (size_t)kid1 * 8);
-  vr0 = *(const uint4*)vg0;
-  *(uint4*)(sm + kso0) = kr0; if (k2) *(uint4*)(sm + kso1) = kr1;
-  *(uint2*)(sm + vso0) = uint2{vr0.x, vr0.y}; *(uint2*)(sm + vso0 + 4) = uint2{vr0.z, vr0.w};
-  __syncthreads();
+      bf16x8 kf = *(const bf16x8*)(Ks + ((ks & 1) ? koo : koe) + (ks >> 1) * 32);
+      kfA[ks] = *(const bf16x8*)(Ks + 32 * 96 + ((ks & 1) ? koo : koe) + (ks >> 1) * 32);
+      sc = __builtin_amdgcn_mfma_f32_32x32x16_bf16(kf, qf[ks], sc, 0, 0, 0);
+    }
+  }
+  int st = 0;
   for (int kt = 0; kt < ntiles; ++kt) {
-    const bool more = (kt + 1 < ntiles);
-    if (more) {
-      const u16* kg = Kb + (size_t)(kt + 1) * 64 * 96;
-      kr0 = *(const uint4*)(kg + (size_t)kid0 * 8); kr1 = *(const uint4*)(kg + (size_t)kid1 * 8);
-      vr0 = *(const uint4*)(vg0 + (kt + 1) * 64);
-    }
-    __builtin_amdgcn_sched_barrier(0);
+    const int st1 = (st + 1) & 3;
+    const int st3 = (st + 3) & 3;
+    if (kt + 3 < ntiles) {
+      const u16* kg = Kb + (size_t)(kt + 3) * 6144;
+      AGLDS16(kg + kg0, lk0 + st3 * ASTG);
+      if (k2) AGLDS16(kg + kg1, lk1 + st3 * ASTG);
+      AGLDS16(vg0 + (kt + 3) * 64, lv0 + st3 * ASTG);
+    }
     if (kt <= mylast) {
-      const u16* Ks = sm + (kt & 1) * ABUF;
-      const u16* Vs = Ks + 64 * KST;
-#pragma unroll 1
+      const u16* Vc = (const u16*)(smem + st * ASTG + KTB);
+      const u16* Kn = (const u16*)(smem + st1 * ASTG);
+#pragma unroll
       for (int sub = 0; sub < 2; ++sub) {
-        f32x16 s0, s1;
-#pragma unroll
-        for (int e = 0; e < 16; ++e) { s0[e] = 0.f; s1[e] = 0.f; }
+        bf16x8 vf0[2], vf1[2];
+#pragma unroll
+        for (int kk = 0; kk < 2; ++kk) {
+          const int cl = ((sub * 2 + kk) * 2 + hh) ^ vsw;
+          const u16* vp = Vc + l31 * 64 + cl * 8;
+          vf0[kk] = *(const bf16x8*)(vp); vf1[kk] = *(const bf16x8*)(vp + 2048);
+        }
 #pragma unroll
         for (int ks = 0; ks < 6; ++ks) {
-          bf16x8 kf = *(const bf16x8*)(Ks + (sub * 32 + l31) * KST + ks * 16 + hh * 8);
-          s0 = __builtin_amdgcn_mfma_f32_32x32x16_bf16(kf, qf[0][ks], s0, 0, 0, 0);
-          s1 = __builtin_amdgcn_mfma_f32_32x32x16_bf16(kf, qf[1][ks], s1, 0, 0, 0);
+          const bf16x8 kx = *(const bf16x8*)(Kn + sub * 32 * 96 + ((ks & 1) ? koo : koe) + (ks >> 1) * 32);
+          if (sub == 0) kfB[ks] = kx; else kfA[ks] = kx;
         }
-        uint4 pk0[2], pk1[2];
+        __builtin_amdgcn_sched_barrier(0);
+        f32x16 sn = zero16;
+#pragma unroll
+        for (int ks = 0; ks < 6; ++ks) sn = __builtin_amdgcn_mfma_f32_32x32x16_bf16((sub == 0) ? kfA[ks] : kfB[ks], qf[ks], sn, 0, 0, 0);
+        uint4 pk[2];
         {
-          float e0[16], e1[16];
-#pragma unroll
-          for (int e = 0; e < 16; ++e) {
-            e0[e] = __builtin_amdgcn_exp2f(s0[e]); e1[e] = __builtin_amdgcn_exp2f(s1[e]);
-            lsum[0] += e0[e]; lsum[1] += e1[e];
-          }
-#pragma unroll
-          for (int kk = 0; kk < 2; ++kk) {
-            pk0[kk] = uint4{pack2(e0[8 * kk], e0[8 * kk + 1]), pack2(e0[8 * kk + 2], e0[8 * kk + 3]), pack2(e0[8 * kk + 4], e0[8 * kk + 5]), pack2(e0[8 * kk + 6], e0[8 * kk + 7])};
-            pk1[kk] = uint4{pack2(e1[8 * kk], e1[8 * kk + 1]), pack2(e1[8 * kk + 2], e1[8 * kk + 3]), pack2(e1[8 * kk + 4], e1[8 * kk + 5]), pack2(e1[8 * kk + 6], e1[8 * kk + 7])};
-          }
+          float ev[16];
+#pragma unroll
+          for (int e = 0; e < 16; ++e) { ev[e] = __builtin_amdgcn_exp2f(sc[e]); lsum += ev[e]; }
+#pragma unroll
+          for (int kk = 0; kk < 2; ++kk)
+            pk[kk] = uint4{pack2(ev[8 * kk], ev[8 * kk + 1]), pack2(ev[8 * kk + 2], ev[8 * kk + 3]), pack2(ev[8 * kk + 4], ev[8 * kk + 5]), pack2(ev[8 * kk + 6], ev[8 * kk + 7])};
         }
 #pragma unroll
         for (int kk = 0; kk < 2; ++kk) {
-          const bf16x8 p0 = __builtin_bit_cast(bf16x8, pk0[kk]);
-          const bf16x8 p1 = __builtin_bit_cast(bf16x8, pk1[kk]);
-#pragma unroll
-          for (int vt = 0; vt < 2; ++vt) {
-            const u16* vp = Vs + (vt * 32 + l31) * VST + sub * 32 + kk * 16 + 4 * hh;
-            uint2 lo = *(const uint2*)vp, hi = *(const uint2*)(vp + 8);
-            const bf16x8 vf = __builtin_bit_cast(bf16x8, uint4{lo.x, lo.y, hi.x, hi.y});
-            o[vt][0] = __builtin_amdgcn_mfma_f32_32x32x16_bf16(vf, p0, o[vt][0], 0, 0, 0);
-            o[vt][1] = __builtin_amdgcn_mfma_f32_32x32x16_bf16(vf, p1, o[vt][1], 0, 0, 0);
-          }
+          const bf16x8 pp = __builtin_bit_cast(bf16x8, pk[kk]);
+          o0 = __builtin_amdgcn_mfma_f32_32x32x16_bf16(vf0[kk], pp, o0, 0, 0, 0);
+          o1 = __builtin_amdgcn_mfma_f32_32x32x16_bf16(vf1[kk], pp, o1, 0, 0, 0);
         }
-      }
-    }
-    __builtin_amdgcn_sched_barrier(0);
-    if (more) {
-      u16* kw = sm + ((kt + 1) & 1) * ABUF;
-      *(uint4*)(kw + kso0) = kr0; if (k2) *(uint4*)(kw + kso1) = kr1;
-      *(uint2*)(kw + vso0) = uint2{vr0.x, vr0.y}; *(uint2*)(kw + vso0 + 4) = uint2{vr0.z, vr0.w};
-    }
-    __syncthreads();
+        sc = sn;
+        __builtin_amdgcn_sched_barrier(0);
+      }
+    }
+    if (kt + 3 < ntiles) {
+      if (k2) asm volatile("s_waitcnt vmcnt(3) lgkmcnt(0)" ::: "memory");
+      else asm volatile("s_waitcnt vmcnt(2) lgkmcnt(0)" ::: "memory");
+    } else {
+      asm volatile("s_waitcnt vmcnt(0) lgkmcnt(0)" ::: "memory");
+    }
+    __builtin_amdgcn_s_barrier();
+    asm volatile("" ::: "memory");
+    st = st1;
   }
   if (mylast >= 0) {
-#pragma unroll
-    for (int qt = 0; qt < 2; ++qt) {
-      float l = lsum[qt] + __shfl_xor(lsum[qt], 32);
-      const float inv = 1.f / l;
-      const int tok = qtok0 + qt * 32 + l31;
-#pragma unroll
-      for (int vt = 0; vt < 2; ++vt)
-#pragma unroll
-        for (int g = 0; g < 4; ++g) {
-          const int vd = vt * 32 + 8 * g + 4 * hh;
-          uint2 w = {pack2(o[vt][qt][4 * g] * inv, o[vt][qt][4 * g + 1] * inv), pack2(o[vt][qt][4 * g + 2] * inv, o[vt][qt][4 * g + 3] * inv)};
-          *(uint2*)(mix + (size_t)tok * 1024 + h * 64 + vd) = w;
-        }
+    const float l = lsum + __shfl_xor(lsum, 32);
+    const float inv = 1.f / l;
+    const int tok = qtok0 + l31;
+#pragma unroll
+    for (int g = 0; g < 4; ++g) {
+      const int vd = 8 * g + 4 * hh;
+      uint2 w0 = {pack2(o0[4 * g] * inv, o0[4 * g + 1] * inv), pack2(o0[4 * g + 2] * inv, o0[4 * g + 3] * inv)};
+      uint2 w1 = {pack2(o1[4 * g] * inv, o1[4 * g + 1] * inv), pack2(o1[4 * g + 2] * inv, o1[4 * g + 3] * inv)};
+      *(uint2*)(mix + (size_t)tok * 1024 + h * 64 + vd) = w0;
+      *(uint2*)(mix + (size_t)tok * 1024 + h * 64 + 32 + vd) = w1;
     }
   }
 }
@@ -987,21 +1009,26 @@
 #ifndef MIX_SUB
 #define MIX_SUB 3
 #endif
+template <int WHICH>
 DI void mixer_phase(const P& p, char* smem) {
   const int G = gridDim.x, b = blockIdx.x;
-  if (MIX_SUB & 1) {
+  if (WHICH & MIX_SUB & 1) {
   for (int round = 0;; ++round) {
     int rank = round * G + ((round & 1) ? (G - 1 - b) : b);
-    if (round * G >= 1024) break;
-    if (rank < 1024) {
-      int qb = 15 - (rank >> 6), bh = rank & 63;
+    if (round * G >= 2048) break;
+    if (rank < 2048) {
+      int qb = 31 - (rank >> 6), bh = rank & 63;
       attn_item(p, bh >> 3, bh & 7, qb, smem);
     }
   }
   for (int it = G - 1 - b; it < 64; it += G) attn_item(p, 8 + (it >> 3), it & 7, 0, smem);
   }
-  if (MIX_SUB & 2)
+  if (WHICH & MIX_SUB & 2)
   for (int it = 2 * b + (threadIdx.x >> 8); it < 4128; it += 2 * G) gla_passC(p, it, smem + (threadIdx.x >> 8) * 69632);
+  if (WHICH & 4)
+  for (int it = 2 * b + (threadIdx.x >> 8); it < 4128; it += 2 * G) gla_passC<1>(p, it, smem + (threadIdx.x >> 8) * 69632);
+  if (WHICH & 8)
+  for (int it = 2 * b + (threadIdx.x >> 8); it < 4128; it += 2 * G) gla_passC<2>(p, it, smem + (threadIdx.x >> 8) * 69632);
 }
 
 DI void fixup_phase(const P& p) {
@@ -1032,13 +1059,13 @@
   cg::grid_group grid = cg::this_grid();
   const float* mods = (const float*)(p.ws + W_MODS);
   const float2* rope = (const float2*)(p.ws + W_ROPE);
-#ifndef DUP_PH
-#define DUP_PH -1
+#ifndef DUP_MASK
+#define DUP_MASK 0
 #endif
-#define PHASE(n, ...) if (PH_EN(n) && ph_lo <= (n) && (n) <= ph_hi) { { __VA_ARGS__ } if (DUP_PH == (n)) { __VA_ARGS__ } } if (ph_lo <= (n) && (n) < ph_hi) grid.sync();
+#define PHASE(n, ...) if (PH_EN(n) && ph_lo <= (n) && (n) <= ph_hi) { { __VA_ARGS__ } if ((DUP_MASK >> (n)) & 1) { __VA_ARGS__ } } if (ph_lo <= (n) && (n) < ph_hi) grid.sync();
   PHASE(0, phase0(p, smem);)
   PHASE(1, prenorm_phase(p, false, p.g_norm1, 0, 1);)
-  PHASE(2, { EpiProj e{(u16*)(p.ws + W_PROJ)};
+  PHASE(2, { EpiProj e{(u16*)(p.ws + W_PROJ), (u16*)(p.ws + W_GVT), (u16*)(p.ws + W_GVTS)};
              gemm_phase((const u16*)(p.ws + W_H), 1024, (const u16*)(p.ws + W_WIN), 1024, 258, 9, e, smem, 0); })
   PHASE(3, { rowlocal_phase(p);
              for (int it = 2 * blockIdx.x + (threadIdx.x >> 8); it < 4128; it += 2 * gridDim.x) gla_passA(p, it, smem + (threadIdx.x >> 8) * 69632); })
@@ -1047,7 +1074,10 @@
              EpiKV e2{(u16*)(p.ws + W_KF), (u16*)(p.ws + W_VTP), (u16*)(p.ws + W_VTS), (const float*)(p.ws + W_KPE), p.g_kn, rope};
              gemm_phase((const u16*)(p.ws + W_CKVB), 256, (const u16*)(p.ws + W_WUKV), 256, 290, 4, e2, smem, 8);
              gla_passB(p); })
-  PHASE(5, mixer_phase(p, smem);)
+#ifndef PROBE_MIX
+#define PROBE_MIX 0
+#endif
+  PHASE(5, if (PROBE_MIX) mixer_phase<PROBE_MIX>(p, smem); mixer_phase<3>(p, smem);)
   PHASE(6, { EpiRes e{&p, nullptr, (float*)(p.ws + W_X1), mods, 2};
              gemm_phase((const u16*)(p.ws + W_H), 1024, (const u16*)(p.ws + W_WOUT), 1024, 258, 4, e, smem, 0); })
   PHASE(7, prenorm_phase(p, true, p.g_norm2, 3, 4);)
```

Result: faster. 4.049 ms (-5.9%).
